# Kernel optimization log

Hardware: AMD Instinct MI355X
Metric: run time of the kernel (lower is better)

Reference implementation:

```python
"""Hybrid bidirectional encoder trunk: DEPTH interleaved layers alternating two token mixers.

Layer i uses mixer (i mod 2): 0 -> 2-D neighbourhood attention over the token grid,
1 -> multi-head latent attention (low-rank compressed KV, decoupled rotary key).
Every layer is one Mamba-style gated sub-layer with sandwich RMSNorm:
    h = RMSNorm_pre(x); [mixer inputs | z] = h @ W_in
    y = (mixer(...) * silu(z)) @ W_out;  x = x + RMSNorm_post(y)

Inputs: x (BATCH, SEQ, D_MODEL) float32, plus per-layer parameters stacked per mixer type.
Output: (BATCH, SEQ, D_MODEL).
"""
import jax
import jax.numpy as jnp
from jax import lax

D_MODEL = 2048
BATCH = 2
SEQ = 8192
DEPTH = 4

GRID_W = 64
N_MIXERS = 2
N_NA_LAYERS = (DEPTH + N_MIXERS - 1) // N_MIXERS
N_MLA_LAYERS = DEPTH // N_MIXERS
RMS_EPS = 1e-6

NA_HEADS = 16
NA_HEAD_DIM = 128
NA_WIDTH = NA_HEADS * NA_HEAD_DIM
NA_KH_MAX = 8
NA_KW = 16

MLA_HEADS = 16
Q_LORA_RANK = 512
KV_LORA_RANK = 512
QK_NOPE_DIM = 128
QK_ROPE_DIM = 64
QK_HEAD_DIM = QK_NOPE_DIM + QK_ROPE_DIM
V_HEAD_DIM = 128
MLA_WIDTH = MLA_HEADS * V_HEAD_DIM
MLA_IN_DIM = Q_LORA_RANK + KV_LORA_RANK + QK_ROPE_DIM + MLA_WIDTH
ROPE_THETA = 10000.0
Q_BLOCK = 128


def rms_norm(x, g):
    xf = x.astype(jnp.float32)
    y = xf * lax.rsqrt(jnp.mean(xf * xf, axis=-1, keepdims=True) + RMS_EPS)
    return (y * g.astype(jnp.float32)).astype(x.dtype)


def rope_tables(length):
    inv_freq = 1.0 / (ROPE_THETA ** (jnp.arange(0, QK_ROPE_DIM, 2, dtype=jnp.float32) / QK_ROPE_DIM))
    ang = jnp.arange(length, dtype=jnp.float32)[:, None] * inv_freq[None, :]
    return jnp.cos(ang), jnp.sin(ang)


def apply_rope(x, cos, sin):
    xf = x.astype(jnp.float32)
    x1, x2 = xf[..., 0::2], xf[..., 1::2]
    c, s = cos[None, :, None, :], sin[None, :, None, :]
    out = jnp.stack([x1 * c - x2 * s, x1 * s + x2 * c], axis=-1)
    return out.reshape(x.shape).astype(x.dtype)


def neighbourhood_attention(q, k, v, rpb):
    B, L, H, Dh = q.shape
    rows = L // GRID_W
    kh = min(NA_KH_MAX, rows)
    kw = NA_KW
    qg = q.reshape(B, rows, GRID_W, H, Dh)
    kg = k.reshape(B, rows, GRID_W, H, Dh)
    vg = v.reshape(B, rows, GRID_W, H, Dh)
    col = jnp.arange(GRID_W)
    col_start = jnp.clip(col - kw // 2, 0, GRID_W - kw)
    col_idx = col_start[:, None] + jnp.arange(kw)[None, :]
    dc = col_idx - col[:, None] + (kw - 1)
    scale = Dh ** -0.5

    def one_row(r):
        row_start = jnp.clip(r - kh // 2, 0, rows - kh)
        k_rows = lax.dynamic_slice_in_dim(kg, row_start, kh, axis=1)
        v_rows = lax.dynamic_slice_in_dim(vg, row_start, kh, axis=1)
        k_nb = jnp.take(k_rows, col_idx, axis=2)
        v_nb = jnp.take(v_rows, col_idx, axis=2)
        q_r = lax.dynamic_index_in_dim(qg, r, axis=1, keepdims=False)
        s = jnp.einsum('bqhd,bxqyhd->bhqxy', q_r, k_nb).astype(jnp.float32) * scale
        dr = row_start + jnp.arange(kh) - r + (NA_KH_MAX - 1)
        bias = rpb[:, dr[None, :, None], dc[:, None, :]]
        s = s + bias[None].astype(jnp.float32)
        p = jax.nn.softmax(s.reshape(B, H, GRID_W, kh * kw), axis=-1)
        p = p.reshape(B, H, GRID_W, kh, kw).astype(v.dtype)
        return jnp.einsum('bhqxy,bxqyhd->bqhd', p, v_nb)

    out = lax.map(one_row, jnp.arange(rows))
    return jnp.transpose(out, (1, 0, 2, 3, 4)).reshape(B, L, H * Dh)


def dense_attention(q, k, v, scale):
    B, L, H, Dq = q.shape
    Dv = v.shape[-1]
    nb = L // Q_BLOCK
    qb = jnp.transpose(q.reshape(B, nb, Q_BLOCK, H, Dq), (1, 0, 2, 3, 4))

    def one_block(qi):
        s = jnp.einsum('bqhd,bkhd->bhqk', qi, k).astype(jnp.float32) * scale
        p = jax.nn.softmax(s, axis=-1).astype(v.dtype)
        return jnp.einsum('bhqk,bkhd->bqhd', p, v)

    o = lax.map(one_block, qb)
    return jnp.transpose(o, (1, 0, 2, 3, 4)).reshape(B, L, H * Dv)


def na_mixer(h, w_in, rpb):
    B, L, _ = h.shape
    q, k, v, z = jnp.split(h @ w_in, 4, axis=-1)
    shp = (B, L, NA_HEADS, NA_HEAD_DIM)
    o = neighbourhood_attention(q.reshape(shp), k.reshape(shp), v.reshape(shp), rpb)
    return o, z


def mla_mixer(h, w_in, q_norm, w_q_b, kv_norm, w_kv_b):
    B, L, _ = h.shape
    splits = [Q_LORA_RANK, Q_LORA_RANK + KV_LORA_RANK, Q_LORA_RANK + KV_LORA_RANK + QK_ROPE_DIM]
    c_q, c_kv, k_rope, z = jnp.split(h @ w_in, splits, axis=-1)
    q = (rms_norm(c_q, q_norm) @ w_q_b).reshape(B, L, MLA_HEADS, QK_HEAD_DIM)
    kv = (rms_norm(c_kv, kv_norm) @ w_kv_b).reshape(B, L, MLA_HEADS, QK_NOPE_DIM + V_HEAD_DIM)
    cos, sin = rope_tables(L)
    q = jnp.concatenate([q[..., :QK_NOPE_DIM], apply_rope(q[..., QK_NOPE_DIM:], cos, sin)], axis=-1)
    k_r = apply_rope(k_rope[:, :, None, :], cos, sin)
    k = jnp.concatenate([kv[..., :QK_NOPE_DIM],
                         jnp.broadcast_to(k_r, (B, L, MLA_HEADS, QK_ROPE_DIM))], axis=-1)
    v = kv[..., QK_NOPE_DIM:]
    o = dense_attention(q, k, v, QK_HEAD_DIM ** -0.5)
    return o, z


def setup_inputs(seed: int = 0) -> dict:
    key = jax.random.key(seed)
    ks = jax.random.split(key, 13)

    def w(k, shape, fan_in):
        return jax.random.normal(k, shape, jnp.float32) * fan_in ** -0.5

    def gain(k, shape):
        return 1.0 + 0.05 * jax.random.normal(k, shape, jnp.float32)

    return {
        "x": jax.random.normal(ks[0], (BATCH, SEQ, D_MODEL), jnp.float32),
        "norm_pre": gain(ks[1], (DEPTH, D_MODEL)),
        "norm_post": gain(ks[2], (DEPTH, D_MODEL)),
        "na_w_in": w(ks[3], (N_NA_LAYERS, D_MODEL, 4 * NA_WIDTH), D_MODEL),
        "na_rpb": 0.1 * jax.random.normal(ks[4], (N_NA_LAYERS, NA_HEADS, 2 * NA_KH_MAX - 1, 2 * NA_KW - 1), jnp.float32),
        "na_w_out": w(ks[5], (N_NA_LAYERS, NA_WIDTH, D_MODEL), NA_WIDTH),
        "mla_w_in": w(ks[6], (N_MLA_LAYERS, D_MODEL, MLA_IN_DIM), D_MODEL),
        "mla_q_norm": gain(ks[7], (N_MLA_LAYERS, Q_LORA_RANK)),
        "mla_w_q_b": w(ks[8], (N_MLA_LAYERS, Q_LORA_RANK, MLA_HEADS * QK_HEAD_DIM), Q_LORA_RANK),
        "mla_kv_norm": gain(ks[9], (N_MLA_LAYERS, KV_LORA_RANK)),
        "mla_w_kv_b": w(ks[10], (N_MLA_LAYERS, KV_LORA_RANK, MLA_HEADS * (QK_NOPE_DIM + V_HEAD_DIM)), KV_LORA_RANK),
        "mla_w_out": w(ks[11], (N_MLA_LAYERS, MLA_WIDTH, D_MODEL), MLA_WIDTH),
    }


def reference(x, norm_pre, norm_post, na_w_in, na_rpb, na_w_out, mla_w_in, mla_q_norm,
              mla_w_q_b, mla_kv_norm, mla_w_kv_b, mla_w_out):
    for i in range(DEPTH):
        h = rms_norm(x, norm_pre[i])
        j = i // N_MIXERS
        if i % N_MIXERS == 0:
            o, z = na_mixer(h, na_w_in[j], na_rpb[j])
            w_out = na_w_out[j]
        else:
            o, z = mla_mixer(h, mla_w_in[j], mla_q_norm[j], mla_w_q_b[j], mla_kv_norm[j], mla_w_kv_b[j])
            w_out = mla_w_out[j]
        y = (o * jax.nn.silu(z)) @ w_out
        x = x + rms_norm(y, norm_post[i])
    return x
```

## Files before the change

kernel.hip:

```cpp
#include <hip/hip_runtime.h>
#include <hip/hip_cooperative_groups.h>
#include <cstdio>
#include <cstdint>
namespace cg = cooperative_groups;
__device__ __forceinline__ int opaque_tid() { int t = threadIdx.x; asm volatile("" : "+v"(t)); return t; }
namespace pg8 {
#define PG8_LAS __attribute__((address_space(3)))
typedef unsigned short bf16_t;
typedef short bf16x8 __attribute__((ext_vector_type(8)));
typedef float f32x4 __attribute__((ext_vector_type(4)));
typedef unsigned u32x4 __attribute__((ext_vector_type(4)));
constexpr int BM = 256, BK = 64, HALF = 128, HTB = HALF * BK * 2  , STAGE_BYTES = 8 * HTB, NXCD = 8, WGM = 8;

__host__ __device__ __forceinline__ int lds_byte(int r, int c) { const int st = (r >> 4) * 2 + (c >> 5), rr = r & 15, cc = c & 31, ob = rr * 64 + cc * 2; return st * 1024 + (ob ^ (((ob >> 9) & 1) << 5)); }
__host__ __device__ __forceinline__ void stage_rc(int b, int& R, int& C) { const int st = b / 1024, sb = b % 1024, swz = sb ^ (((sb >> 9) & 1) << 5); R = (st >> 1) * 16 + swz / 64; C = (st & 1) * 32 + (swz % 64) / 2; }
__host__ __device__ __forceinline__ int perm32(int rho) { const int n = rho >> 4, i = rho & 15; return 8 * (i >> 2) + 4 * n + (i & 3); }

struct Unit { int pm, pn; };
struct Gemm { const bf16_t* A; const bf16_t* Bt; int M, N, K; };

struct StaticOrder {
    int nM, nN, nwg, G, c;
    __host__ __device__ void init(int M, int N, int G_, int c_) { nM = M / BM; nN = N / BM; nwg = nM * nN; G = G_; c = c_; }
    __host__ __device__ bool next(int i, Unit& u) const {
        const long L = (long)i * G + c; if (L >= nwg) return false;
        int wgid = (int)L; { const int q = nwg / NXCD, r = nwg % NXCD, xcd = wgid % NXCD, off = wgid / NXCD; wgid = (xcd < r ? xcd * (q + 1) : r * (q + 1) + (xcd - r) * q) + off; }
        const int nig = WGM * nN, gid = wgid / nig, fm = gid * WGM, gsz = (nM - fm) < WGM ? (nM - fm) : WGM;
        u.pm = fm + ((wgid % nig) % gsz); u.pn = (wgid % nig) / gsz; return true;
    }
    __device__ __forceinline__ void a_ready(const Unit&) const {}
    __device__ __forceinline__ void done(const Unit&) const {}
};

__device__ __forceinline__ unsigned cvt_pk_bf16(float lo, float hi) { unsigned r; asm volatile("v_cvt_pk_bf16_f32 %0, %1, %2" : "=v"(r) : "v"(lo), "v"(hi)); return r; }
typedef float f32x2 __attribute__((ext_vector_type(2)));
__device__ __forceinline__ f32x2 gelu_pk(f32x2 v) {
    const f32x2 av = __builtin_elementwise_abs(v), d = av * 0.2316418882f + 1.0f;
    f32x2 t; t.x = __builtin_amdgcn_rcpf(d.x); t.y = __builtin_amdgcn_rcpf(d.y);
    f32x2 q = t * 0.5307027145f + (-0.7265760135f); q = q * t + 0.7107068705f; q = q * t + (-0.142248368f); q = q * t + 0.127414796f; q = q * t;
    const f32x2 s = (v * v) * (-0.72134752044f);
    f32x2 e; e.x = __builtin_amdgcn_exp2f(s.x); e.y = __builtin_amdgcn_exp2f(s.y);
    const f32x2 m = v * (q * e), r = v - m;
    f32x2 o; o.x = v.x < 0.f ? m.x : r.x; o.y = v.y < 0.f ? m.y : r.y; return o;
}

template <int ACT  > struct EpiBf16 {
    static constexpr bool PERM = true, AFTER_DRAIN = false; static_assert(ACT == 0 || ACT == 1, "EpiBf16: ACT is 0 (none) or 1 (gelu_pk)");
    bf16_t* O; int ldc; const float* bias; int split_cols; size_t split_stride; float scale0;
    __device__ __forceinline__ void operator()(const f32x4 (&acc)[2][2][4][2], const Unit& u, int wr, int wc, int fr, int fq) const {
        const int row0 = u.pm * BM + wr * 64 + fr; int colt = u.pn * BM; bf16_t* base = O;
        float sc = 1.f; if (split_cols) { const int t = colt / split_cols; base += (size_t)t * split_stride; colt -= t * split_cols; if (t == 0) sc = scale0; }
        const int col0 = colt + wc * 32 + 8 * fq, bcol0 = u.pn * BM + wc * 32 + 8 * fq;
        f32x4 bv[2][2];
#pragma unroll
        for (int bj = 0; bj < 2; ++bj)
#pragma unroll
            for (int n = 0; n < 2; ++n) bv[bj][n] = bias ? *(const f32x4*)(bias + bcol0 + bj * HALF + 4 * n) : (f32x4){0.f, 0.f, 0.f, 0.f};
#pragma unroll
        for (int ai = 0; ai < 2; ++ai)
#pragma unroll
            for (int m = 0; m < 4; ++m) { bf16_t* rowp = base + (size_t)(row0 + ai * HALF + m * 16) * ldc + col0;
#pragma unroll
                for (int bj = 0; bj < 2; ++bj) { f32x4 v0 = acc[ai][bj][m][0] + bv[bj][0], v1 = acc[ai][bj][m][1] + bv[bj][1];
                    if (ACT == 1) { f32x2 a = gelu_pk((f32x2){v0[0], v0[1]}), b = gelu_pk((f32x2){v0[2], v0[3]}), c = gelu_pk((f32x2){v1[0], v1[1]}), d = gelu_pk((f32x2){v1[2], v1[3]});
                        v0 = (f32x4){a.x, a.y, b.x, b.y}; v1 = (f32x4){c.x, c.y, d.x, d.y}; }
                    v0 = v0 * sc; v1 = v1 * sc; u32x4 w; w.x = cvt_pk_bf16(v0[0], v0[1]); w.y = cvt_pk_bf16(v0[2], v0[3]); w.z = cvt_pk_bf16(v1[0], v1[1]); w.w = cvt_pk_bf16(v1[2], v1[3]);
                    *(u32x4*)(rowp + bj * HALF) = w; } }
    }
};
template <class Epi, class Sched, bool ALIGN_EPI = false, bool SP2 = false>
__device__ __forceinline__ void gemm_phase(PG8_LAS unsigned char* lds, const Gemm g, const Sched& S, const Epi& E) {
    const int tid = opaque_tid(), wid = __builtin_amdgcn_readfirstlane(tid >> 6), lane = tid & 63, wr = wid >> 2, wc = wid & 3, fr = lane & 15, fq = lane >> 4;
    const int K = g.K, nt = K / BK;
    unsigned voffA[2], voffB[2];
#pragma unroll
    for (int i = 0; i < 2; ++i) { int R, C; stage_rc(tid * 16 + i * 8192, R, C); const int Rb = Epi::PERM ? ((R & ~31) + perm32(R & 31)) : R;
        voffA[i] = (unsigned)(R * BK + C) * 2u; voffB[i] = (unsigned)(Rb * BK + C) * 2u; }
    const size_t kstep = (size_t)(BK * 2);
    const size_t hstep = (size_t)HALF * K * 2;
    const size_t tstep = 2 * hstep;
    const size_t kstepA = (size_t)g.M * BK * 2;
    const size_t kstepB = (size_t)g.N * BK * 2, hstepB = (size_t)HALF * BK * 2, tstepB = 2 * hstepB;
    const unsigned ldsw = (unsigned)wid * 1024u;
    const int aoff = lds_byte(wr * 64 + fr, fq * 8), boff = lds_byte(wc * 32 + fr, fq * 8);
#define PG8_SA(b, h) (((b) * 2 + (h)) * HTB)
#define PG8_SB(b, h) ((4 + (b) * 2 + (h)) * HTB)
#define PG8_STAGE(bufoff, gbase, voff) do { _Pragma("unroll") for (int _i = 0; _i < 2; ++_i) \
        __builtin_amdgcn_global_load_lds((const unsigned*)((const char*)(gbase) + (voff)[_i]), (PG8_LAS unsigned*)(lds + (bufoff) + ldsw + _i * 8192), 16, 0, 0); } while (0)
#define PG8_LDA(dst, b, h) do { _Pragma("unroll") for (int m = 0; m < 4; ++m) _Pragma("unroll") for (int k = 0; k < 2; ++k) dst[m][k] = *(const PG8_LAS bf16x8*)(lds + PG8_SA(b, h) + aoff + m * 2048 + k * 1024); } while (0)
#define PG8_LDB(dst, b, h) do { _Pragma("unroll") for (int n = 0; n < 2; ++n) _Pragma("unroll") for (int k = 0; k < 2; ++k) dst[n][k] = *(const PG8_LAS bf16x8*)(lds + PG8_SB(b, h) + boff + n * 2048 + k * 1024); } while (0)
#define PG8_MMA(ai, bj, At, Bt) do { __builtin_amdgcn_s_setprio(1); _Pragma("unroll") for (int m = 0; m < 4; ++m) _Pragma("unroll") for (int n = 0; n < 2; ++n) _Pragma("unroll") for (int k = 0; k < 2; ++k) \
        acc[ai][bj][m][n] = __builtin_amdgcn_mfma_f32_16x16x32_bf16(Bt[n][k], At[m][k], acc[ai][bj][m][n], 0, 0, 0); __builtin_amdgcn_s_setprio(0); } while (0)
#define PG8_WAIT_V(n) asm volatile("s_waitcnt vmcnt(" #n ")" ::: "memory")
#define PG8_WAIT_L(n) asm volatile("s_waitcnt lgkmcnt(" #n ")" ::: "memory")
#define PG8_BAR __builtin_amdgcn_s_barrier()
#define PG8_SCHED __builtin_amdgcn_sched_barrier(0)
    Unit cur, nxt; int ui = 0;
    if (!S.next(0, cur)) return;
    f32x4 acc[2][2][4][2];
#pragma unroll
    for (int a = 0; a < 2; ++a)
#pragma unroll
        for (int b = 0; b < 2; ++b)
#pragma unroll
            for (int m = 0; m < 4; ++m)
#pragma unroll
                for (int n = 0; n < 2; ++n) acc[a][b][m][n] = (f32x4){0.f, 0.f, 0.f, 0.f};
    bf16x8 At[4][2], B0[2][2], B1[2][2];
    const char* cA = (const char*)g.A + (size_t)cur.pm * tstepB; const char* cB = (const char*)g.Bt + (size_t)cur.pn * tstepB;
    S.a_ready(cur);
    if constexpr (SP2) {
        PG8_STAGE(PG8_SB(0, 0), cB, voffB); PG8_STAGE(PG8_SB(0, 1), cB + hstepB, voffB); PG8_STAGE(PG8_SA(0, 0), cA, voffA); PG8_STAGE(PG8_SA(0, 1), cA + hstepB, voffA);
        if (wr == 1) PG8_BAR;
        PG8_WAIT_V(2); PG8_BAR;
        PG8_STAGE(PG8_SB(1, 0), cB + kstepB, voffB); PG8_STAGE(PG8_SA(1, 0), cA + kstepA, voffA); PG8_STAGE(PG8_SB(1, 1), cB + hstepB + kstepB, voffB);
        PG8_WAIT_V(6); PG8_BAR;
    } else {
        PG8_STAGE(PG8_SB(0, 0), cB, voffB); PG8_STAGE(PG8_SA(0, 0), cA, voffA); PG8_STAGE(PG8_SB(0, 1), cB + hstepB, voffB); PG8_STAGE(PG8_SA(0, 1), cA + hstepB, voffA);
        if (wr == 1) PG8_BAR;
        PG8_WAIT_V(4); PG8_BAR;
        PG8_STAGE(PG8_SB(1, 0), cB + kstepB, voffB); PG8_STAGE(PG8_SA(1, 0), cA + kstepA, voffA); PG8_STAGE(PG8_SB(1, 1), cB + hstepB + kstepB, voffB);
        PG8_WAIT_V(6); PG8_BAR;
    }
    for (;;) {
        const bool has_next = S.next(ui + 1, nxt);
        const char* nA = has_next ? (const char*)g.A + (size_t)nxt.pm * tstepB : cA; const char* nB = has_next ? (const char*)g.Bt + (size_t)nxt.pn * tstepB : cB;
        for (int t = 0; t < nt; t += 2) {
            const bool last = (t == nt - 2);
            const char* a1 = cA + (size_t)(t + 1) * kstepA;
            const char* a2 = last ? nA : cA + (size_t)(t + 2) * kstepA; const char* b2 = last ? nB : cB + (size_t)(t + 2) * kstepB;
            const char* a3 = a2 + kstepA; const char* b3 = b2 + kstepB;
            if (last && has_next) S.a_ready(nxt);
            if constexpr (SP2) {
            PG8_LDB(B0, 0, 0); PG8_LDB(B1, 0, 1); PG8_SCHED; PG8_LDA(At, 0, 0); PG8_STAGE(PG8_SA(1, 1), a1 + hstepB, voffA);
            PG8_WAIT_V(8); PG8_WAIT_L(0); PG8_BAR; PG8_MMA(0, 0, At, B0); PG8_MMA(0, 1, At, B1); PG8_BAR; PG8_SCHED;
            PG8_LDA(At, 0, 1); PG8_STAGE(PG8_SB(0, 0), b2, voffB); PG8_STAGE(PG8_SB(0, 1), b2 + hstepB, voffB); PG8_STAGE(PG8_SA(0, 0), a2, voffA);
            PG8_WAIT_V(8); PG8_WAIT_L(0); PG8_BAR; PG8_MMA(1, 0, At, B0); PG8_MMA(1, 1, At, B1); PG8_BAR; PG8_SCHED;
            PG8_LDB(B0, 1, 0); PG8_LDB(B1, 1, 1); PG8_SCHED; PG8_LDA(At, 1, 0); PG8_STAGE(PG8_SA(0, 1), a2 + hstepB, voffA);
            PG8_WAIT_V(8); PG8_WAIT_L(0); PG8_BAR; PG8_MMA(0, 0, At, B0); PG8_MMA(0, 1, At, B1); PG8_BAR; PG8_SCHED;
            PG8_LDA(At, 1, 1); PG8_STAGE(PG8_SB(1, 0), b3, voffB); PG8_STAGE(PG8_SB(1, 1), b3 + hstepB, voffB); PG8_STAGE(PG8_SA(1, 0), a3, voffA);
            PG8_WAIT_V(8); PG8_WAIT_L(0); PG8_BAR; PG8_MMA(1, 0, At, B0); PG8_MMA(1, 1, At, B1); PG8_BAR; PG8_SCHED;
            } else {
            PG8_LDB(B0, 0, 0); PG8_SCHED; PG8_LDA(At, 0, 0); PG8_STAGE(PG8_SA(1, 1), a1 + hstepB, voffA);
            PG8_WAIT_L(8); PG8_BAR; PG8_WAIT_L(0); PG8_MMA(0, 0, At, B0); PG8_BAR; PG8_SCHED;
            PG8_LDB(B1, 0, 1); PG8_STAGE(PG8_SB(0, 0), b2, voffB);
            PG8_BAR; PG8_WAIT_L(0); PG8_MMA(0, 1, At, B1); PG8_BAR;
            PG8_LDA(At, 0, 1); PG8_STAGE(PG8_SA(0, 0), a2, voffA);
            PG8_BAR; PG8_WAIT_L(0); PG8_MMA(1, 0, At, B0); PG8_BAR; PG8_SCHED;
            PG8_STAGE(PG8_SB(0, 1), b2 + hstepB, voffB);
            PG8_WAIT_V(6); PG8_BAR; PG8_MMA(1, 1, At, B1); PG8_BAR;
            PG8_LDB(B0, 1, 0); PG8_SCHED; PG8_LDA(At, 1, 0); PG8_STAGE(PG8_SA(0, 1), a2 + hstepB, voffA);
            PG8_WAIT_L(8); PG8_BAR; PG8_WAIT_L(0); PG8_MMA(0, 0, At, B0); PG8_BAR; PG8_SCHED;
            PG8_LDB(B1, 1, 1); PG8_STAGE(PG8_SB(1, 0), b3, voffB);
            PG8_BAR; PG8_WAIT_L(0); PG8_MMA(0, 1, At, B1); PG8_BAR;
            PG8_LDA(At, 1, 1); PG8_STAGE(PG8_SA(1, 0), a3, voffA);
            PG8_BAR; PG8_WAIT_L(0); PG8_MMA(1, 0, At, B0); PG8_BAR; PG8_SCHED;
            PG8_STAGE(PG8_SB(1, 1), b3 + hstepB, voffB);
            PG8_WAIT_V(6); PG8_BAR; PG8_MMA(1, 1, At, B1); PG8_BAR;
            }
        }
        if constexpr (ALIGN_EPI) { if (wr == 0) PG8_BAR; }
        if constexpr (!Epi::AFTER_DRAIN) { E(acc, cur, wr, wc, fr, fq); S.done(cur); }
        if (!has_next) break;
#pragma unroll
        for (int a = 0; a < 2; ++a)
#pragma unroll
            for (int b = 0; b < 2; ++b)
#pragma unroll
                for (int m = 0; m < 4; ++m)
#pragma unroll
                    for (int n = 0; n < 2; ++n) acc[a][b][m][n] = (f32x4){0.f, 0.f, 0.f, 0.f};
        cur = nxt; cA = nA; cB = nB; ++ui;
        if constexpr (ALIGN_EPI) { if (wr == 1) PG8_BAR; }
    }
    PG8_WAIT_V(0);
    if constexpr (!ALIGN_EPI) { if (wr == 0) PG8_BAR; }
    PG8_BAR;
    if constexpr (Epi::AFTER_DRAIN) { E.fused(acc, cur, wr, wc, fr, fq, lds, wid, lane); S.done(cur); }
#undef PG8_SA
#undef PG8_SB
#undef PG8_STAGE
#undef PG8_LDA
#undef PG8_LDB
#undef PG8_MMA
#undef PG8_WAIT_V
#undef PG8_WAIT_L
#undef PG8_BAR
#undef PG8_SCHED
}
}
#ifndef REP_CONV
#define REP_CONV 1
#endif
#ifndef REP_MID
#define REP_MID 1
#endif
#ifndef REP_SYNC
#define REP_SYNC 1
#endif
#ifndef REP_NA
#define REP_NA 1
#endif
#ifndef REP_MLA
#define REP_MLA 1
#endif
#ifndef REP_GEMM
#define REP_GEMM 1
#endif
#ifndef EN_GEMM
#define EN_GEMM 1
#endif
#ifndef EN_NA
#define EN_NA 1
#endif
#ifndef EN_MLA
#define EN_MLA 1
#endif
#ifndef EN_ROW
#define EN_ROW 1
#endif
#ifndef EN_PRO
#define EN_PRO 1
#endif
#ifndef EN_MID
#define EN_MID 1
#endif

constexpr int SEQ = 8192, BATCH = 2, DM = 2048, M_TOK = BATCH * SEQ, DEPTH = 4;
constexpr int NA_N = 8192, MLA_NP = 3328  , QB_N = 3072, KVB_N = 4096, LORA = 512;
constexpr float RMS_EPS = 1e-6f;
constexpr int NWAVES = 8;
#define LAS __attribute__((address_space(3)))
typedef unsigned short bf16_t;
typedef unsigned v4u __attribute__((ext_vector_type(4)));
typedef unsigned v2u __attribute__((ext_vector_type(2)));
typedef float f32x4 __attribute__((ext_vector_type(4)));

__device__ __forceinline__ float bf2f(unsigned h) { return __uint_as_float(h << 16); }
__device__ __forceinline__ unsigned f2bf(float f) { unsigned u = __float_as_uint(f); return (u + 0x7fffu + ((u >> 16) & 1u)) >> 16; }
__device__ __forceinline__ unsigned pk2(float lo, float hi) { return f2bf(lo) | (f2bf(hi) << 16); }
__device__ __forceinline__ float wave_sum(float v) {
    v += __uint_as_float(__builtin_amdgcn_mov_dpp(__float_as_uint(v), 0xB1, 0xF, 0xF, true));
    v += __uint_as_float(__builtin_amdgcn_mov_dpp(__float_as_uint(v), 0x4E, 0xF, 0xF, true));
    v += __uint_as_float(__builtin_amdgcn_mov_dpp(__float_as_uint(v), 0x141, 0xF, 0xF, true));
    v += __uint_as_float(__builtin_amdgcn_mov_dpp(__float_as_uint(v), 0x140, 0xF, 0xF, true));
    { auto rr = __builtin_amdgcn_permlane16_swap(__float_as_uint(v), __float_as_uint(v), false, false); v = __uint_as_float(rr[0]) + __uint_as_float(rr[1]); }
    { auto rr = __builtin_amdgcn_permlane32_swap(__float_as_uint(v), __float_as_uint(v), false, false); v = __uint_as_float(rr[0]) + __uint_as_float(rr[1]); }
    return v;
}
#define LDS_WAIT() asm volatile("s_waitcnt lgkmcnt(0)" ::: "memory")

constexpr size_t MiB = 1u << 20;
constexpr size_t WS_COS = 1 * MiB, WS_SIN = 2 * MiB;
constexpr size_t WS_A_WIN = 4 * MiB, WS_A_WOUT = 36 * MiB;
constexpr size_t WS_B_WIN = 44 * MiB, WS_B_WQB = 57 * MiB, WS_B_WKVB = 60 * MiB, WS_B_WOUT = 64 * MiB;
constexpr size_t WS_H = 72 * MiB;
constexpr size_t WS_BIG = 136 * MiB;
constexpr size_t WS_QKVZ = WS_BIG;
constexpr size_t WS_WINO = WS_BIG, WS_Q = 240 * MiB, WS_KV = 336 * MiB, WS_CQN = 464 * MiB, WS_CKVN = 480 * MiB, WS_KR = 496 * MiB;
constexpr size_t WS_Y = WS_BIG;
constexpr size_t WS_B_WIN2 = 498 * MiB;
constexpr size_t WS_END = 511 * MiB;

namespace att {
using bf16x8 = __attribute__((ext_vector_type(8))) short;
using s16x4  = __attribute__((ext_vector_type(4))) short;
using f32x16 = __attribute__((ext_vector_type(16))) float;
using u32x4  = __attribute__((ext_vector_type(4))) unsigned;
constexpr int NW = 8, QBLK = 32, KVBLK = 64;
constexpr int SHM_V = 16384, SHM_KN = 16384, SHM_KR = 8192;
constexpr int L_V = 0, L_KN = 2 * SHM_V, L_KR = L_KN + 2 * SHM_KN, L_WS = L_KR + 2 * SHM_KR, L_RPB = L_WS + NW * 64 * 4, L_END = L_RPB + 4096;
#define KSWZ(row, colB) ((row) * 256 + ((colB) ^ (((row) & 15) << 4)))
#define RSWZ(row, colB) ((row) * 128 + ((colB) ^ ((((row) >> 1) & 7) << 4)))
#define SBAR() __builtin_amdgcn_sched_barrier(0)
__device__ __forceinline__ int crow(int r, int hi) { return (r & 3) + 8 * (r >> 2) + 4 * hi; }
__device__ __forceinline__ unsigned cvtpk(float lo, float hi) {
  unsigned r; asm volatile("v_cvt_pk_bf16_f32 %0, %1, %2" : "=v"(r) : "v"(lo), "v"(hi)); return r;
}
constexpr float THR = 8.f;
__device__ __forceinline__ void partialSM(f32x16& p0, f32x16& p1, float& m_reg, float& mn, float& alpha, const float C, const float THRS) {
  float pmax = p0[0];
#pragma unroll
  for (int r = 1; r < 16; ++r) pmax = fmaxf(pmax, p0[r]);
#pragma unroll
  for (int r = 0; r < 16; ++r) pmax = fmaxf(pmax, p1[r]);
  { auto rr = __builtin_amdgcn_permlane32_swap(__float_as_uint(pmax), __float_as_uint(pmax), false, false);
    pmax = fmaxf(__uint_as_float(rr[0]), __uint_as_float(rr[1])); }
  if (__builtin_expect(__all(pmax - m_reg <= THRS), 1)) { mn = m_reg; alpha = 1.f; }
  else { mn = fmaxf(m_reg, pmax); alpha = __builtin_amdgcn_exp2f((m_reg - mn) * C); m_reg = mn; }
  float mnC = -mn * C;
#pragma unroll
  for (int r = 0; r < 16; ++r) p0[r] = fmaf(p0[r], C, mnC);
#pragma unroll
  for (int r = 0; r < 16; ++r) p1[r] = fmaf(p1[r], C, mnC);
#pragma unroll
  for (int r = 0; r < 16; ++r) p0[r] = __builtin_amdgcn_exp2f(p0[r]);
}
__device__ __forceinline__ void finishSM(f32x16& p0, f32x16& p1, float alpha, float& l_reg, bf16x8& pa0, bf16x8& pa1, bf16x8& pa2, bf16x8& pa3) {
#pragma unroll
  for (int r = 0; r < 16; ++r) p1[r] = __builtin_amdgcn_exp2f(p1[r]);
  float ps = 0;
#pragma unroll
  for (int r = 0; r < 16; ++r) ps += p0[r];
#pragma unroll
  for (int r = 0; r < 16; ++r) ps += p1[r];
  { auto rr = __builtin_amdgcn_permlane32_swap(__float_as_uint(ps), __float_as_uint(ps), false, false);
    ps = __uint_as_float(rr[0]) + __uint_as_float(rr[1]); }
  l_reg = l_reg * alpha + ps;
#define PK4(P, BASE, OUT) do { unsigned a0 = cvtpk(P[BASE + 0], P[BASE + 1]), a1 = cvtpk(P[BASE + 2], P[BASE + 3]);   \
    unsigned b0 = cvtpk(P[BASE + 4], P[BASE + 5]), b1 = cvtpk(P[BASE + 6], P[BASE + 7]);                              \
    auto r0 = __builtin_amdgcn_permlane32_swap(a0, b0, false, false); auto r1 = __builtin_amdgcn_permlane32_swap(a1, b1, false, false); \
    u32x4 w = {r0[0], r1[0], r0[1], r1[1]}; OUT = *reinterpret_cast<bf16x8*>(&w); } while (0)
  PK4(p0, 0, pa0); PK4(p0, 8, pa1); PK4(p1, 0, pa2); PK4(p1, 8, pa3);
#undef PK4
}
__device__ __forceinline__ int v_st(int k, int c) { const int kk = (k & ~0xC) | ((k & 4) << 1) | ((k & 8) >> 1); return ((kk >> 3) * 4 + (c >> 5)) * 512 + ((kk & 7) * 32 + (c & 31)) * 2; }
__device__ __forceinline__ int v_rd_base(int lane) { return ((lane & 3) << 3) | (((lane >> 2) & 3) << 6) | (((lane >> 4) & 1) << 5) | (((lane >> 5) & 1) << 8); }
constexpr int v_rd_off(int d0, int ks, int half) { return d0 * 512 + ks * 4096 + half * 2048; }
template <int OFF> __device__ __forceinline__ s16x4 tr_read(int vb) {
  s16x4 r; asm volatile("ds_read_b64_tr_b16 %0, %1 offset:%2" : "=&v"(r) : "v"(vb), "i"(OFF) : "memory"); return r;
}
template <int D0> __device__ __forceinline__ void pv_one(f32x16& od, int vb, bf16x8 pa0, bf16x8 pa1, bf16x8 pa2, bf16x8 pa3) {
  const s16x4 l0 = tr_read<v_rd_off(D0, 0, 0)>(vb), h0 = tr_read<v_rd_off(D0, 0, 1)>(vb), l1 = tr_read<v_rd_off(D0, 1, 0)>(vb), h1 = tr_read<v_rd_off(D0, 1, 1)>(vb);
  const s16x4 l2 = tr_read<v_rd_off(D0, 2, 0)>(vb), h2 = tr_read<v_rd_off(D0, 2, 1)>(vb), l3 = tr_read<v_rd_off(D0, 3, 0)>(vb), h3 = tr_read<v_rd_off(D0, 3, 1)>(vb);
  asm volatile("s_waitcnt lgkmcnt(0)" ::: "memory"); SBAR();
#define PK(L, H) (bf16x8){L[0], L[1], L[2], L[3], H[0], H[1], H[2], H[3]}
  od = __builtin_amdgcn_mfma_f32_32x32x16_bf16(pa0, PK(l0, h0), od, 0, 0, 0);
  od = __builtin_amdgcn_mfma_f32_32x32x16_bf16(pa1, PK(l1, h1), od, 0, 0, 0);
  od = __builtin_amdgcn_mfma_f32_32x32x16_bf16(pa2, PK(l2, h2), od, 0, 0, 0);
  od = __builtin_amdgcn_mfma_f32_32x32x16_bf16(pa3, PK(l3, h3), od, 0, 0, 0);
#undef PK
}
__device__ __forceinline__ void pv_d0(f32x16* o, int vb, bf16x8 pa0, bf16x8 pa1, bf16x8 pa2, bf16x8 pa3) {
  pv_one<0>(o[0], vb, pa0, pa1, pa2, pa3); pv_one<1>(o[1], vb, pa0, pa1, pa2, pa3); pv_one<2>(o[2], vb, pa0, pa1, pa2, pa3); pv_one<3>(o[3], vb, pa0, pa1, pa2, pa3);
}

template <bool MLA>
__device__ __forceinline__ void attn_unit(char* lds, const bf16_t* __restrict__ Qp, const bf16_t* __restrict__ Knp, const bf16_t* __restrict__ Vp,
                                          const bf16_t* __restrict__ Krp, const bf16_t* __restrict__ Zp, bf16_t* __restrict__ Op, const int NT,
                                          const int R0, const int r0row, const float* __restrict__ rpb_h,
                                          const float* __restrict__ cs_tab, const float* __restrict__ sn_tab, const int pos0) {
  constexpr int LDQ = MLA ? QB_N : NA_N, LDK = MLA ? KVB_N : NA_N, LDZ = MLA ? MLA_NP : NA_N, NQ = MLA ? 12 : 8;
  constexpr float SCALE = MLA ? 0.07216878364870322f : 0.08838834764831845f;
  constexpr float C = SCALE * 1.4426950408889634f, THRS = THR / SCALE;
  const int tid = opaque_tid(), wid = __builtin_amdgcn_readfirstlane(tid >> 6), lane = tid & 63, r32 = lane & 31, hi = lane >> 5;
  float* wsf = (float*)(lds + L_WS) + wid * 64; float* li_l = wsf; float* al_l = wsf + 32;
  float* tab = (float*)(lds + L_RPB) + 256;
  float m_reg = -1e30f, l_reg = 0.f; f32x16 o[4] = {}; bf16x8 qr[NQ];
  const bf16_t* Qw = Qp + (long)(wid * QBLK + r32) * LDQ + hi * 8;
#pragma unroll
  for (int d0 = 0; d0 < 8; ++d0) qr[d0] = *reinterpret_cast<const bf16x8*>(Qw + d0 * 16);
  if constexpr (MLA) {
    const int pos = pos0 + wid * QBLK + r32;
#pragma unroll
    for (int d0 = 0; d0 < 4; ++d0) {
      const u32x4 raw = *reinterpret_cast<const u32x4*>(Qw + 128 + d0 * 16);
      const int i0 = d0 * 8 + hi * 4;
      const f32x4 cc = *reinterpret_cast<const f32x4*>(cs_tab + pos * 32 + i0), ss = *reinterpret_cast<const f32x4*>(sn_tab + pos * 32 + i0);
      u32x4 w;
#pragma unroll
      for (int p = 0; p < 4; ++p) { const float x1 = bf2f(raw[p] & 0xffffu), x2 = bf2f(raw[p] >> 16); w[p] = cvtpk(x1 * cc[p] - x2 * ss[p], x1 * ss[p] + x2 * cc[p]); }
      qr[8 + d0] = *reinterpret_cast<bf16x8*>(&w);
    }
  } else {
    for (int i = tid; i < 15 * 31; i += NW * 64) tab[i] = rpb_h[i] * (1.0f / SCALE);
  }
  const int sr = tid >> 4, sc = (tid & 15) * 8, vst0 = v_st(sr, sc), vst1 = v_st(32 + sr, sc);
  const int krow = tid >> 3, kcol = (tid & 7) * 8;
  const int vb0 = (int)(uintptr_t)(lds + L_V) + v_rd_base(lane);
  bf16x8 vs0, vs1, ks0, ks1, kr0;
#define SLOAD(k0) do { vs0 = *reinterpret_cast<const bf16x8*>(&Vp[(long)((k0) + sr) * LDK + sc]); vs1 = *reinterpret_cast<const bf16x8*>(&Vp[(long)((k0) + 32 + sr) * LDK + sc]); \
    ks0 = *reinterpret_cast<const bf16x8*>(&Knp[(long)((k0) + sr) * LDK + sc]); ks1 = *reinterpret_cast<const bf16x8*>(&Knp[(long)((k0) + 32 + sr) * LDK + sc]); \
    if constexpr (MLA) kr0 = *reinterpret_cast<const bf16x8*>(&Krp[(long)((k0) + krow) * 64 + kcol]); } while (0)
#define SWRITE(b) do { *(bf16x8*)(lds + L_V + (b) * SHM_V + vst0) = vs0; *(bf16x8*)(lds + L_V + (b) * SHM_V + vst1) = vs1; \
    *(bf16x8*)(lds + L_KN + (b) * SHM_KN + KSWZ(sr, sc * 2)) = ks0; *(bf16x8*)(lds + L_KN + (b) * SHM_KN + KSWZ(32 + sr, sc * 2)) = ks1; \
    if constexpr (MLA) *(bf16x8*)(lds + L_KR + (b) * SHM_KR + RSWZ(krow, kcol * 2)) = kr0; } while (0)
  const int rq = r0row + (wid >> 1), cq = 32 * (wid & 1) + r32;
  const int rs = min(max(rq - 4, 0), 120), cs = min(max(cq - 8, 0), 48);
  SLOAD(0); SWRITE(0); __syncthreads();
  for (int j = 0; j < NT; ++j) {
    const int b = j & 1;
    if (j + 1 < NT) SLOAD((j + 1) * KVBLK);
    bool active = true;
    if constexpr (!MLA) { const int R = R0 + j; active = (R >= rs) && (R < rs + 8); }
    if (active) {
      f32x16 p0 = {}, p1 = {};
      const char* Ks = lds + L_KN + b * SHM_KN;
#pragma unroll
      for (int d0 = 0; d0 < 8; ++d0) { const int cb = d0 * 32 + hi * 16;
        const bf16x8 b0 = *reinterpret_cast<const bf16x8*>(Ks + KSWZ(r32, cb));
        const bf16x8 b1 = *reinterpret_cast<const bf16x8*>(Ks + KSWZ(32 + r32, cb));
        p0 = __builtin_amdgcn_mfma_f32_32x32x16_bf16(b0, qr[d0], p0, 0, 0, 0);
        p1 = __builtin_amdgcn_mfma_f32_32x32x16_bf16(b1, qr[d0], p1, 0, 0, 0); }
      if constexpr (MLA) {
        const char* Kr = lds + L_KR + b * SHM_KR;
#pragma unroll
        for (int d0 = 0; d0 < 4; ++d0) { const int cb = d0 * 32 + hi * 16;
          const bf16x8 b0 = *reinterpret_cast<const bf16x8*>(Kr + RSWZ(r32, cb));
          const bf16x8 b1 = *reinterpret_cast<const bf16x8*>(Kr + RSWZ(32 + r32, cb));
          p0 = __builtin_amdgcn_mfma_f32_32x32x16_bf16(b0, qr[8 + d0], p0, 0, 0, 0);
          p1 = __builtin_amdgcn_mfma_f32_32x32x16_bf16(b1, qr[8 + d0], p1, 0, 0, 0); }
      } else {
        const int dr = R0 + j - rq + 7; const float* tb = tab + dr * 31 - cq + 15;
#pragma unroll
        for (int r = 0; r < 16; ++r) { const int kc = crow(r, hi);
          const float b0 = tb[kc], b1 = tb[kc + 32];
          p0[r] = ((unsigned)(kc - cs) < 16u) ? p0[r] + b0 : -INFINITY;
          p1[r] = ((unsigned)(kc + 32 - cs) < 16u) ? p1[r] + b1 : -INFINITY; }
      }
      float mn, alpha; bf16x8 pa0, pa1, pa2, pa3;
      partialSM(p0, p1, m_reg, mn, alpha, C, THRS);
      finishSM(p0, p1, alpha, l_reg, pa0, pa1, pa2, pa3);
      if (__any(alpha < 1.f)) { if (hi == 0) al_l[r32] = alpha; asm volatile("s_waitcnt lgkmcnt(0)" ::: "memory");
#pragma unroll
        for (int d = 0; d < 4; ++d)
#pragma unroll
          for (int r = 0; r < 16; ++r) o[d][r] *= al_l[crow(r, hi)]; }
      SBAR();
      pv_d0(o, vb0 + b * SHM_V, pa0, pa1, pa2, pa3);
    }
    if (j + 1 < NT) SWRITE(b ^ 1);
    __syncthreads();
  }
  if (hi == 0) li_l[r32] = l_reg; asm volatile("s_waitcnt lgkmcnt(0)" ::: "memory");
  float rli[16];
#pragma unroll
  for (int r = 0; r < 16; ++r) rli[r] = __builtin_amdgcn_rcpf(li_l[crow(r, hi)]);
  { unsigned zr[16][4];
#pragma unroll
    for (int r = 0; r < 16; ++r) { const long trow = wid * QBLK + crow(r, hi);
#pragma unroll
      for (int d0 = 0; d0 < 4; ++d0) zr[r][d0] = Zp[trow * LDZ + d0 * 32 + r32]; }
    asm volatile("s_waitcnt vmcnt(0)" ::: "memory"); SBAR();
#pragma unroll
    for (int r = 0; r < 16; ++r) { const long trow = wid * QBLK + crow(r, hi);
#pragma unroll
      for (int d0 = 0; d0 < 4; ++d0) { const float z = bf2f(zr[r][d0]); const float v = o[d0][r] * rli[r];
        const float g = v * z * __builtin_amdgcn_rcpf(1.f + __expf(-z));
        Op[((size_t)(d0 >> 1) * M_TOK + trow) * 64 + (d0 & 1) * 32 + r32] = (bf16_t)f2bf(g); } } }
  __syncthreads();
#undef SLOAD
#undef SWRITE
}
constexpr int P_V = 0, P_KN = 3 * SHM_V, P_KR = P_KN + 3 * SHM_KN, P_WS = P_KR + 3 * SHM_KR, P_END = P_WS + NW * 64 * 4;
__device__ __forceinline__ void glds16(const void* gsrc, unsigned lds_dst) { unsigned keep;
  asm volatile("s_mov_b32 %0, m0\n\ts_mov_b32 m0, %2\n\ts_nop 0\n\tglobal_load_lds_dwordx4 %1, off\n\ts_mov_b32 m0, %0" : "=&s"(keep) : "v"(gsrc), "s"(lds_dst) : "memory"); }
__device__ __forceinline__ void glds16s(const void* sbase, unsigned voff, unsigned lds_dst) { unsigned keep;
  asm volatile("s_mov_b32 %0, m0\n\ts_mov_b32 m0, %2\n\ts_nop 0\n\tglobal_load_lds_dwordx4 %1, %3\n\ts_mov_b32 m0, %0" : "=&s"(keep) : "v"(voff), "s"(lds_dst), "s"(sbase) : "memory"); }
#define WAIT_BAR(N) asm volatile("s_waitcnt vmcnt(" #N ") lgkmcnt(0)\n\ts_barrier" ::: "memory")
__device__ __forceinline__ void qkt192(f32x16& p0, f32x16& p1, const char* Ks, const char* Kr, const bf16x8* qr, int r32, int hi) {
  p0 = f32x16{}; p1 = f32x16{};
#pragma unroll
  for (int d0 = 0; d0 < 8; ++d0) { const int cb = d0 * 32 + hi * 16;
    const bf16x8 b0 = *reinterpret_cast<const bf16x8*>(Ks + KSWZ(r32, cb));
    const bf16x8 b1 = *reinterpret_cast<const bf16x8*>(Ks + KSWZ(32 + r32, cb));
    p0 = __builtin_amdgcn_mfma_f32_32x32x16_bf16(b0, qr[d0], p0, 0, 0, 0);
    p1 = __builtin_amdgcn_mfma_f32_32x32x16_bf16(b1, qr[d0], p1, 0, 0, 0); }
#pragma unroll
  for (int d0 = 0; d0 < 4; ++d0) { const int cb = d0 * 32 + hi * 16;
    const bf16x8 b0 = *reinterpret_cast<const bf16x8*>(Kr + RSWZ(r32, cb));
    const bf16x8 b1 = *reinterpret_cast<const bf16x8*>(Kr + RSWZ(32 + r32, cb));
    p0 = __builtin_amdgcn_mfma_f32_32x32x16_bf16(b0, qr[8 + d0], p0, 0, 0, 0);
    p1 = __builtin_amdgcn_mfma_f32_32x32x16_bf16(b1, qr[8 + d0], p1, 0, 0, 0); }
}


typedef short v4i16_t __attribute__((ext_vector_type(4)));
typedef __attribute__((address_space(3))) const char* lds_cptr;
__device__ __forceinline__ s16x4 vtr(lds_cptr p) { return __builtin_bit_cast(s16x4, __builtin_amdgcn_ds_read_tr16_b64_v4i16((__attribute__((address_space(3))) v4i16_t*)p)); }
#define MX3(a, b, c) __builtin_fmaxf(__builtin_fmaxf((a), (b)), (c))
__device__ __forceinline__ void qkt192n(f32x16& p0, f32x16& p1, const char* Ks, const char* Kr, const bf16x8* qr, const f32x16& negm, int r32, int hi) {
#pragma unroll
  for (int d0 = 0; d0 < 8; ++d0) { const int cb = d0 * 32 + hi * 16;
    const bf16x8 b0 = *reinterpret_cast<const bf16x8*>(Ks + KSWZ(r32, cb));
    const bf16x8 b1 = *reinterpret_cast<const bf16x8*>(Ks + KSWZ(32 + r32, cb));
    if (d0 == 0) { p0 = __builtin_amdgcn_mfma_f32_32x32x16_bf16(b0, qr[0], negm, 0, 0, 0); p1 = __builtin_amdgcn_mfma_f32_32x32x16_bf16(b1, qr[0], negm, 0, 0, 0); }
    else { p0 = __builtin_amdgcn_mfma_f32_32x32x16_bf16(b0, qr[d0], p0, 0, 0, 0); p1 = __builtin_amdgcn_mfma_f32_32x32x16_bf16(b1, qr[d0], p1, 0, 0, 0); } }
#pragma unroll
  for (int d0 = 0; d0 < 4; ++d0) { const int cb = d0 * 32 + hi * 16;
    const bf16x8 b0 = *reinterpret_cast<const bf16x8*>(Kr + RSWZ(r32, cb));
    const bf16x8 b1 = *reinterpret_cast<const bf16x8*>(Kr + RSWZ(32 + r32, cb));
    p0 = __builtin_amdgcn_mfma_f32_32x32x16_bf16(b0, qr[8 + d0], p0, 0, 0, 0);
    p1 = __builtin_amdgcn_mfma_f32_32x32x16_bf16(b1, qr[8 + d0], p1, 0, 0, 0); }
}
__device__ __forceinline__ float rowmax32(const f32x16& p0, const f32x16& p1) {
  float a = MX3(p0[0], p0[1], p1[0]), b = MX3(p0[2], p0[3], p1[1]); a = MX3(a, p1[2], p1[3]);
#pragma unroll
  for (int r = 4; r < 16; r += 4) { a = MX3(a, p0[r], p0[r + 1]); b = MX3(b, p0[r + 2], p0[r + 3]); a = MX3(a, p1[r], p1[r + 1]); b = MX3(b, p1[r + 2], p1[r + 3]); }
  float m = __builtin_fmaxf(a, b);
  auto rr = __builtin_amdgcn_permlane32_swap(__float_as_uint(m), __float_as_uint(m), false, false);
  return __builtin_fmaxf(__uint_as_float(rr[0]), __uint_as_float(rr[1]));
}
__device__ __forceinline__ void finishSMn(f32x16& p0, f32x16& p1, float& l_reg, bf16x8& pa0, bf16x8& pa1, bf16x8& pa2, bf16x8& pa3) {
#pragma unroll
  for (int r = 0; r < 16; ++r) p1[r] = __builtin_amdgcn_exp2f(p1[r]);
  float ps = 0, ps2 = 0;
#pragma unroll
  for (int r = 0; r < 16; ++r) ps += p0[r];
#pragma unroll
  for (int r = 0; r < 16; ++r) ps2 += p1[r];
  ps += ps2;
  { auto rr = __builtin_amdgcn_permlane32_swap(__float_as_uint(ps), __float_as_uint(ps), false, false);
    ps = __uint_as_float(rr[0]) + __uint_as_float(rr[1]); }
  l_reg += ps;
#define PK4(P, BASE, OUT) do { unsigned a0 = cvtpk(P[BASE + 0], P[BASE + 1]), a1 = cvtpk(P[BASE + 2], P[BASE + 3]);   \
    unsigned b0 = cvtpk(P[BASE + 4], P[BASE + 5]), b1 = cvtpk(P[BASE + 6], P[BASE + 7]);                              \
    auto r0 = __builtin_amdgcn_permlane32_swap(a0, b0, false, false); auto r1 = __builtin_amdgcn_permlane32_swap(a1, b1, false, false); \
    u32x4 w = {r0[0], r1[0], r0[1], r1[1]}; OUT = *reinterpret_cast<bf16x8*>(&w); } while (0)
  PK4(p0, 0, pa0); PK4(p0, 8, pa1); PK4(p1, 0, pa2); PK4(p1, 8, pa3);
#undef PK4
}
__device__ __forceinline__ void mla_unit(char* lds, const bf16_t* __restrict__ Qp, const bf16_t* __restrict__ Knp, const bf16_t* __restrict__ Vp,
                                         const bf16_t* __restrict__ Krp, const bf16_t* __restrict__ Zp, bf16_t* __restrict__ Op, const int NT,
                                         const float* __restrict__ cs_tab, const float* __restrict__ sn_tab, const int pos0,
                                         const bf16_t* nKnp, const bf16_t* nVp, const bf16_t* nKrp, const bool first, const bool has_next) {
  constexpr int LDQ = QB_N, LDK = 256, LDZ = 256;
  constexpr float SCALE = 0.07216878364870322f;
  constexpr float C = SCALE * 1.4426950408889634f, THRS = THR / SCALE;
  const int tid = opaque_tid(), wid = __builtin_amdgcn_readfirstlane(tid >> 6), lane = tid & 63, r32 = lane & 31, hi = lane >> 5;
  float* wsf = (float*)(lds + P_WS) + wid * 64; float* li_l = wsf; float* al_l = wsf + 32;
  const unsigned lds0 = (unsigned)(uintptr_t)lds;
  const int pk = (wid & 3) + 8 * (wid >> 2);
  const int krow_n = 4 * pk + (lane >> 4);
  const unsigned kn_off = (unsigned)(krow_n * LDK + (((lane & 15) ^ (krow_n & 15)) << 3)) * 2u;
  const int krow_r = 8 * wid + (lane >> 3);
  const unsigned kr_off = (unsigned)(krow_r * 64 + (((lane & 7) ^ ((krow_r >> 1) & 7)) << 3)) * 2u;
  const int vst_ = 2 * wid + (lane >> 5), vkk = (vst_ >> 2) * 8 + ((lane >> 2) & 7), vkey = (vkk & ~0xC) | ((vkk & 4) << 1) | ((vkk & 8) >> 1), vcol = (vst_ & 3) * 32 + (lane & 3) * 8;
  const unsigned v_off = (unsigned)(vkey * LDK + vcol) * 2u;
  const unsigned kn_dst = lds0 + P_KN + pk * 1024, kr_dst = lds0 + P_KR + wid * 1024, v_dst = lds0 + P_V + wid * 1024;
#define DMA_K(t, slot) do { const bf16_t* s_ = Knp + (long)(t) * (KVBLK * LDK); const unsigned d_ = (unsigned)__builtin_amdgcn_readfirstlane(kn_dst + (slot) * SHM_KN); \
    glds16s(s_, kn_off, d_); glds16s(s_ + 16 * LDK, kn_off, d_ + 4096); glds16s(Krp + (long)(t) * (KVBLK * 64), kr_off, (unsigned)__builtin_amdgcn_readfirstlane(kr_dst + (slot) * SHM_KR)); } while (0)
#define DMA_V(t, slot) do { const bf16_t* s_ = Vp + (long)(t) * (KVBLK * LDK); const unsigned d_ = (unsigned)__builtin_amdgcn_readfirstlane(v_dst + (slot) * SHM_V); \
    glds16s(s_, v_off, d_); glds16s(s_ + 32 * LDK, v_off, d_ + 8192); } while (0)
#define DMA_K2(KB, RB, t, slot) do { const bf16_t* s_ = (KB) + (long)(t) * (KVBLK * LDK); const unsigned d_ = (unsigned)__builtin_amdgcn_readfirstlane(kn_dst + (slot) * SHM_KN); \
    glds16s(s_, kn_off, d_); glds16s(s_ + 16 * LDK, kn_off, d_ + 4096); glds16s((RB) + (long)(t) * (KVBLK * 64), kr_off, (unsigned)__builtin_amdgcn_readfirstlane(kr_dst + (slot) * SHM_KR)); } while (0)
#define DMA_V2(VB, t, slot) do { const bf16_t* s_ = (VB) + (long)(t) * (KVBLK * LDK); const unsigned d_ = (unsigned)__builtin_amdgcn_readfirstlane(v_dst + (slot) * SHM_V); \
    glds16s(s_, v_off, d_); glds16s(s_ + 32 * LDK, v_off, d_ + 8192); } while (0)
  if (first) { DMA_K(0, 0); DMA_V(0, 0); DMA_K(1, 1); DMA_V(1, 1); DMA_K(2, 2); }
  float l_reg = 0.f; f32x16 o[4] = {}; bf16x8 qr[12];
  const bf16_t* Qw = Qp + (long)(wid * QBLK + r32) * LDQ + hi * 8;
#pragma unroll
  for (int d0 = 0; d0 < 8; ++d0) { const u32x4 raw = *reinterpret_cast<const u32x4*>(Qw + d0 * 16); u32x4 w;
#pragma unroll
    for (int p = 0; p < 4; ++p) w[p] = cvtpk(bf2f(raw[p] & 0xffffu) * C, bf2f(raw[p] >> 16) * C);
    qr[d0] = *reinterpret_cast<bf16x8*>(&w); }
  { const int pos = pos0 + wid * QBLK + r32;
#pragma unroll
    for (int d0 = 0; d0 < 4; ++d0) {
      const u32x4 raw = *reinterpret_cast<const u32x4*>(Qw + 128 + d0 * 16);
      const int i0 = d0 * 8 + hi * 4;
      const f32x4 cc = *reinterpret_cast<const f32x4*>(cs_tab + pos * 32 + i0) * C, ss = *reinterpret_cast<const f32x4*>(sn_tab + pos * 32 + i0) * C;
      u32x4 w;
#pragma unroll
      for (int p = 0; p < 4; ++p) { const float x1 = bf2f(raw[p] & 0xffffu), x2 = bf2f(raw[p] >> 16); w[p] = cvtpk(x1 * cc[p] - x2 * ss[p], x1 * ss[p] + x2 * cc[p]); }
      qr[8 + d0] = *reinterpret_cast<bf16x8*>(&w);
    } }
  f32x16 pA0, pA1, pB0, pB1; bf16x8 pa0, pa1, pa2, pa3;
  constexpr float THRL = THR * 1.4426950408889634f;
  float mhat = 0.f; f32x16 negm = f32x16{}; asm volatile("" : "+v"(negm));
  const lds_cptr vp0 = (lds_cptr)lds + P_V + v_rd_base(lane);
  const lds_cptr kn0 = (lds_cptr)lds + P_KN, kr0 = (lds_cptr)lds + P_KR;
#define NEWMAX(P0, P1, FORCE) do { const float rm = rowmax32(P0, P1); resc = false; \
    if ((FORCE) || __builtin_expect(__any(rm > THRL), 0)) { const float dl = (FORCE) ? rm : __builtin_fmaxf(rm, 0.f); mhat += dl; \
      _Pragma("unroll") for (int r = 0; r < 16; ++r) { P0[r] -= dl; P1[r] -= dl; } \
      _Pragma("unroll") for (int r = 0; r < 16; ++r) negm[r] = -mhat; asm volatile("" : "+v"(negm)); \
      const float f = __builtin_amdgcn_exp2f(-dl); l_reg *= f; if (hi == 0) al_l[r32] = f; resc = true; } } while (0)
#define NEWMAX_TAIL(P0, P1, RM) do { resc = false; \
    if (__builtin_expect(__any((RM) > THRL), 0)) { const float dl = __builtin_fmaxf((RM), 0.f); mhat += dl; \
      _Pragma("unroll") for (int r = 0; r < 16; ++r) { P0[r] -= dl; P1[r] -= dl; } \
      _Pragma("unroll") for (int r = 0; r < 16; ++r) negm[r] = -mhat; asm volatile("" : "+v"(negm)); \
      const float f = __builtin_amdgcn_exp2f(-dl); l_reg *= f; if (hi == 0) al_l[r32] = f; resc = true; } } while (0)
#define RESC() do { if (resc) { asm volatile("s_waitcnt lgkmcnt(0)" ::: "memory"); \
    _Pragma("unroll") for (int d = 0; d < 4; ++d) _Pragma("unroll") for (int r = 0; r < 16; ++r) o[d][r] *= al_l[crow(r, hi)]; } } while (0)
#define EXP16(P) do { _Pragma("unroll") for (int r = 0; r < 16; ++r) P[r] = __builtin_amdgcn_exp2f(P[r]); } while (0)
#define PIN(x) asm volatile("" : "+v"(x))
#define LDSV(T, p) (*(const __attribute__((address_space(3))) T*)(p))
#define KLD1(G, F) do { const int D_ = (G) >> 1, W_ = (G) & 1; \
    if (D_ < 8) { F = LDSV(bf16x8, kn0 + kso + KSWZ(32 * W_ + r32, D_ * 32 + hi * 16)); } \
    else { F = LDSV(bf16x8, kr0 + kro + RSWZ(32 * W_ + r32, (D_ - 8) * 32 + hi * 16)); } } while (0)
#define VLD(H, F) do { F[0] = vtr(vp0 + vso + v_rd_off((H) & 3, (H) >> 2, 0)); F[1] = vtr(vp0 + vso + v_rd_off((H) & 3, (H) >> 2, 1)); } while (0)
#define PSWAP(A0, A1, B0, B1, OUT) do { auto r0_ = __builtin_amdgcn_permlane32_swap(A0, B0, false, false); auto r1_ = __builtin_amdgcn_permlane32_swap(A1, B1, false, false); \
    u32x4 w_ = {r0_[0], r1_[0], r0_[1], r1_[1]}; OUT = __builtin_bit_cast(bf16x8, w_); } while (0)
  bool resc = false; float sum0 = 0.f;
#define HALF0(P0) do { sum0 = 0.f; _Pragma("unroll") for (int r = 0; r < 16; ++r) sum0 += P0[r]; \
    { unsigned a0_ = cvtpk(P0[0], P0[1]), a1_ = cvtpk(P0[2], P0[3]), b0_ = cvtpk(P0[4], P0[5]), b1_ = cvtpk(P0[6], P0[7]); PSWAP(a0_, a1_, b0_, b1_, pa0); } \
    { unsigned a0_ = cvtpk(P0[8], P0[9]), a1_ = cvtpk(P0[10], P0[11]), b0_ = cvtpk(P0[12], P0[13]), b1_ = cvtpk(P0[14], P0[15]); PSWAP(a0_, a1_, b0_, b1_, pa1); } } while (0)
#define DMA_PIECE(i, j) do { \
    if ((i) < 2) { if ((j) + 2 < NT) { const bf16_t* s_ = Vp + (long)((j) + 2) * (KVBLK * LDK) + (i) * 32 * LDK; glds16s(s_, v_off, (unsigned)__builtin_amdgcn_readfirstlane(v_dst + s2 * SHM_V + (i) * 8192)); } } \
    else if ((i) < 4) { if ((j) + 3 < NT) { const bf16_t* s_ = Knp + (long)((j) + 3) * (KVBLK * LDK) + ((i) - 2) * 16 * LDK; glds16s(s_, kn_off, (unsigned)__builtin_amdgcn_readfirstlane(kn_dst + s0 * SHM_KN + ((i) - 2) * 4096)); } } \
    else { if ((j) + 3 < NT) glds16s(Krp + (long)((j) + 3) * (KVBLK * 64), kr_off, (unsigned)__builtin_amdgcn_readfirstlane(kr_dst + s0 * SHM_KR)); } } while (0)
  WAIT_BAR(10);
  qkt192n(pA0, pA1, (const char*)lds + P_KN, (const char*)lds + P_KR, qr, negm, r32, hi); NEWMAX(pA0, pA1, true); EXP16(pA0); HALF0(pA0);
  int s0 = 0, s1 = 1, s2 = 2;
#define STEP(PC0, PC1, PN0, PN1, j) do { \
    if ((j) + 2 < NT) WAIT_BAR(5); else WAIT_BAR(2); \
    const int kso = s1 * SHM_KN, kro = s1 * SHM_KR, vso = s0 * SHM_V; \
    bf16x8 kf[5]; s16x4 vf[4][2]; unsigned ca0, ca1, cb0, cb1; float sumA = sum0; \
    SBAR(); KLD1(0, kf[0]); KLD1(1, kf[1]); KLD1(2, kf[2]); KLD1(3, kf[3]); SBAR(); \
    _Pragma("unroll") for (int g = 0; g < 24; ++g) { const int d = g >> 1, w = g & 1; \
      if (g + 4 < 24) KLD1(g + 4, kf[(g + 4) % 5]); \
      if (g == 21) { VLD(0, vf[0]); } if (g == 22) { VLD(1, vf[1]); } if (g == 23) { VLD(2, vf[2]); } \
      if (w == 0) PN0 = __builtin_amdgcn_mfma_f32_32x32x16_bf16(kf[g % 5], qr[d], (d == 0) ? negm : PN0, 0, 0, 0); \
      else        PN1 = __builtin_amdgcn_mfma_f32_32x32x16_bf16(kf[g % 5], qr[d], (d == 0) ? negm : PN1, 0, 0, 0); \
      if (g < 16) { PC1[g] = __builtin_amdgcn_exp2f(PC1[g]); if (g >= 1) sumA += PC1[g - 1]; PIN(sumA); } \
      if (g == 16) { sumA += PC1[15]; PIN(sumA); } \
      if (g == 9) { ca0 = cvtpk(PC1[0], PC1[1]); ca1 = cvtpk(PC1[2], PC1[3]); } \
      if (g == 10) { cb0 = cvtpk(PC1[4], PC1[5]); cb1 = cvtpk(PC1[6], PC1[7]); } \
      if (g == 11) { PSWAP(ca0, ca1, cb0, cb1, pa2); PIN(pa2); } \
      if (g == 17) { ca0 = cvtpk(PC1[8], PC1[9]); ca1 = cvtpk(PC1[10], PC1[11]); } \
      if (g == 18) { cb0 = cvtpk(PC1[12], PC1[13]); cb1 = cvtpk(PC1[14], PC1[15]); } \
      if (g == 19) { PSWAP(ca0, ca1, cb0, cb1, pa3); PIN(pa3); } \
      if (g == 20) { auto rr_ = __builtin_amdgcn_permlane32_swap(__float_as_uint(sumA), __float_as_uint(sumA), false, false); \
                     l_reg += __uint_as_float(rr_[0]) + __uint_as_float(rr_[1]); PIN(l_reg); } \
      SBAR(); } \
    sum0 = 0.f; SBAR(); \
    _Pragma("unroll") for (int h = 0; h < 16; ++h) { \
      if (h + 3 < 16) VLD(h + 3, vf[(h + 3) & 3]); \
      if (h < 5) DMA_PIECE(h, j); \
      { const bf16x8 vb_ = (bf16x8){vf[h & 3][0][0], vf[h & 3][0][1], vf[h & 3][0][2], vf[h & 3][0][3], vf[h & 3][1][0], vf[h & 3][1][1], vf[h & 3][1][2], vf[h & 3][1][3]}; \
        const bf16x8 pa_ = (h >> 2) == 0 ? pa0 : (h >> 2) == 1 ? pa1 : (h >> 2) == 2 ? pa2 : pa3; \
        o[h & 3] = __builtin_amdgcn_mfma_f32_32x32x16_bf16(pa_, vb_, o[h & 3], 0, 0, 0); } \
      if (h >= 4 && h < 12) { PN0[2 * h - 8] = __builtin_amdgcn_exp2f(PN0[2 * h - 8]); PN0[2 * h - 7] = __builtin_amdgcn_exp2f(PN0[2 * h - 7]); if (h >= 5) { sum0 += PN0[2 * h - 10]; sum0 += PN0[2 * h - 9]; } PIN(PN0); PIN(sum0); } \
      if (h == 12) { sum0 += PN0[14]; sum0 += PN0[15]; PIN(sum0); } \
      if (h == 8) { ca0 = cvtpk(PN0[0], PN0[1]); ca1 = cvtpk(PN0[2], PN0[3]); } \
      if (h == 9) { cb0 = cvtpk(PN0[4], PN0[5]); cb1 = cvtpk(PN0[6], PN0[7]); } \
      if (h == 10) { PSWAP(ca0, ca1, cb0, cb1, pa0); PIN(pa0); } \
      if (h == 12) { ca0 = cvtpk(PN0[8], PN0[9]); ca1 = cvtpk(PN0[10], PN0[11]); } \
      if (h == 13) { cb0 = cvtpk(PN0[12], PN0[13]); cb1 = cvtpk(PN0[14], PN0[15]); } \
      if (h == 14) { PSWAP(ca0, ca1, cb0, cb1, pa1); PIN(pa1); } \
      SBAR(); \
      if (h == 3) { NEWMAX(PN0, PN1, false); SBAR(); } } \
    RESC(); { const int t_ = s0; s0 = s1; s1 = s2; s2 = t_; } } while (0)
  int j = 0;
  for (; j + 2 < NT; j += 2) { STEP(pA0, pA1, pB0, pB1, j); STEP(pB0, pB1, pA0, pA1, j + 1); }
  STEP(pA0, pA1, pB0, pB1, j);
  WAIT_BAR(0);
  { EXP16(pB1); float s_ = sum0;
#pragma unroll
    for (int r = 0; r < 16; ++r) s_ += pB1[r];
    auto rr_ = __builtin_amdgcn_permlane32_swap(__float_as_uint(s_), __float_as_uint(s_), false, false); l_reg += __uint_as_float(rr_[0]) + __uint_as_float(rr_[1]);
    { unsigned a0_ = cvtpk(pB1[0], pB1[1]), a1_ = cvtpk(pB1[2], pB1[3]), b0_ = cvtpk(pB1[4], pB1[5]), b1_ = cvtpk(pB1[6], pB1[7]); PSWAP(a0_, a1_, b0_, b1_, pa2); }
    { unsigned a0_ = cvtpk(pB1[8], pB1[9]), a1_ = cvtpk(pB1[10], pB1[11]), b0_ = cvtpk(pB1[12], pB1[13]), b1_ = cvtpk(pB1[14], pB1[15]); PSWAP(a0_, a1_, b0_, b1_, pa3); } }
  SBAR();
  pv_d0(o, (int)(lds0 + P_V) + v_rd_base(lane) + s0 * SHM_V, pa0, pa1, pa2, pa3);
  asm volatile("s_waitcnt lgkmcnt(0)\n\ts_barrier" ::: "memory");
  if (has_next) { DMA_K2(nKnp, nKrp, 0, 0); DMA_V2(nVp, 0, 0); DMA_K2(nKnp, nKrp, 1, 1); DMA_V2(nVp, 1, 1); DMA_K2(nKnp, nKrp, 2, 2); }
  if (hi == 0) li_l[r32] = l_reg; asm volatile("s_waitcnt lgkmcnt(0)" ::: "memory");
  float rli[16];
#pragma unroll
  for (int r = 0; r < 16; ++r) rli[r] = __builtin_amdgcn_rcpf(li_l[crow(r, hi)]);
  { unsigned zr[16][4];
#pragma unroll
    for (int r = 0; r < 16; ++r) { const long trow = wid * QBLK + crow(r, hi);
#pragma unroll
      for (int d0 = 0; d0 < 4; ++d0) zr[r][d0] = Zp[trow * LDZ + d0 * 32 + r32]; }
    asm volatile("s_waitcnt vmcnt(0)" ::: "memory"); SBAR();
#pragma unroll
    for (int r = 0; r < 16; ++r) { const long trow = wid * QBLK + crow(r, hi);
#pragma unroll
      for (int d0 = 0; d0 < 4; ++d0) { const float z = bf2f(zr[r][d0]); const float v = o[d0][r] * rli[r];
        const float g = v * z * __builtin_amdgcn_rcpf(1.f + __expf(-z));
        Op[((size_t)(d0 >> 1) * M_TOK + trow) * 64 + (d0 & 1) * 32 + r32] = (bf16_t)f2bf(g); } } }
  asm volatile("s_waitcnt vmcnt(0) lgkmcnt(0)\n\ts_barrier" ::: "memory");
#undef DMA_K
#undef DMA_V
#undef DMA_K2
#undef DMA_V2
#undef RESC
#undef STEP
#undef NEWMAX
#undef NEWMAX_TAIL
#undef EXP16
#undef PIN
#undef LDSV
#undef KLD1
#undef VLD
#undef PSWAP
#undef HALF0
#undef DMA_PIECE
}
#undef WAIT_BAR
#undef MX3
__device__ __forceinline__ void na_unit(char* lds, const bf16_t* __restrict__ Qp, const bf16_t* __restrict__ Knp, const bf16_t* __restrict__ Vp,
                                        const bf16_t* __restrict__ Zp, bf16_t* __restrict__ Op, const int NT, const int R0, const int r0row, const float* __restrict__ rpb_h) {
  constexpr int LDQ = NA_N, LDK = NA_N, LDZ = NA_N;
  constexpr float SCALE = 0.08838834764831845f;
  constexpr float C = SCALE * 1.4426950408889634f, THRS = THR / SCALE;
  constexpr int N_TAB = P_WS + NW * 64 * 4;
  const int tid = opaque_tid(), wid = __builtin_amdgcn_readfirstlane(tid >> 6), lane = tid & 63, r32 = lane & 31, hi = lane >> 5;
  float* wsf = (float*)(lds + P_WS) + wid * 64; float* li_l = wsf; float* al_l = wsf + 32;
  float* tab = (float*)(lds + N_TAB) + 256;
  const unsigned lds0 = (unsigned)(uintptr_t)lds;
  const int pk = (wid & 3) + 8 * (wid >> 2);
  const int krow_n = 4 * pk + (lane >> 4);
  const unsigned kn_off = (unsigned)(krow_n * LDK + (((lane & 15) ^ (krow_n & 15)) << 3)) * 2u;
  const int vst_ = 2 * wid + (lane >> 5), vkk = (vst_ >> 2) * 8 + ((lane >> 2) & 7), vkey = (vkk & ~0xC) | ((vkk & 4) << 1) | ((vkk & 8) >> 1), vcol = (vst_ & 3) * 32 + (lane & 3) * 8;
  const unsigned v_off = (unsigned)(vkey * LDK + vcol) * 2u;
  const unsigned kn_dst = lds0 + P_KN + pk * 1024, v_dst = lds0 + P_V + wid * 1024;
#define DMA_T(t, slot) do { const bf16_t* sk_ = Knp + (long)(t) * (KVBLK * LDK); const bf16_t* sv_ = Vp + (long)(t) * (KVBLK * LDK); \
    const unsigned dk_ = (unsigned)__builtin_amdgcn_readfirstlane(kn_dst + (slot) * SHM_KN), dv_ = (unsigned)__builtin_amdgcn_readfirstlane(v_dst + (slot) * SHM_V); \
    glds16s(sk_, kn_off, dk_); glds16s(sk_ + 16 * LDK, kn_off, dk_ + 4096); glds16s(sv_, v_off, dv_); glds16s(sv_ + 32 * LDK, v_off, dv_ + 8192); } while (0)
  DMA_T(0, 0); DMA_T(1, 1);
  float m_reg = -1e30f, l_reg = 0.f; f32x16 o[4] = {}; bf16x8 qr[8];
  const bf16_t* Qw = Qp + (long)(wid * QBLK + r32) * LDQ + hi * 8;
#pragma unroll
  for (int d0 = 0; d0 < 8; ++d0) qr[d0] = *reinterpret_cast<const bf16x8*>(Qw + d0 * 16);
  for (int i = tid; i < 15 * 31; i += NW * 64) tab[i] = rpb_h[i] * (1.0f / SCALE);
  const int vb0 = (int)(lds0 + P_V) + v_rd_base(lane);
  const int rq = r0row + (wid >> 1), cq = 32 * (wid & 1) + r32;
  const int rs = min(max(rq - 4, 0), 120), cs = min(max(cq - 8, 0), 48);
  int s0 = 0, s2 = 2;
  for (int j = 0; j < NT; ++j) {
    if (j + 1 < NT) asm volatile("s_waitcnt vmcnt(4) lgkmcnt(0)\n\ts_barrier" ::: "memory"); else asm volatile("s_waitcnt vmcnt(0) lgkmcnt(0)\n\ts_barrier" ::: "memory");
    if (j + 2 < NT) DMA_T(j + 2, s2);
    const int R = R0 + j;
    if ((R >= rs) && (R < rs + 8)) {
      f32x16 p0 = {}, p1 = {};
      const char* Ks = lds + P_KN + s0 * SHM_KN;
#pragma unroll
      for (int d0 = 0; d0 < 8; ++d0) { const int cb = d0 * 32 + hi * 16;
        const bf16x8 b0 = *reinterpret_cast<const bf16x8*>(Ks + KSWZ(r32, cb));
        const bf16x8 b1 = *reinterpret_cast<const bf16x8*>(Ks + KSWZ(32 + r32, cb));
        p0 = __builtin_amdgcn_mfma_f32_32x32x16_bf16(b0, qr[d0], p0, 0, 0, 0);
        p1 = __builtin_amdgcn_mfma_f32_32x32x16_bf16(b1, qr[d0], p1, 0, 0, 0); }
      { const int dr = R - rq + 7; const float* tb = tab + dr * 31 - cq + 15;
#pragma unroll
        for (int r = 0; r < 16; ++r) { const int kc = crow(r, hi);
          const float b0 = tb[kc], b1 = tb[kc + 32];
          p0[r] = ((unsigned)(kc - cs) < 16u) ? p0[r] + b0 : -INFINITY;
          p1[r] = ((unsigned)(kc + 32 - cs) < 16u) ? p1[r] + b1 : -INFINITY; } }
      float mn, alpha; bf16x8 pa0, pa1, pa2, pa3;
      partialSM(p0, p1, m_reg, mn, alpha, C, THRS);
      finishSM(p0, p1, alpha, l_reg, pa0, pa1, pa2, pa3);
      if (__any(alpha < 1.f)) { if (hi == 0) al_l[r32] = alpha; asm volatile("s_waitcnt lgkmcnt(0)" ::: "memory");
#pragma unroll
        for (int d = 0; d < 4; ++d)
#pragma unroll
          for (int r = 0; r < 16; ++r) o[d][r] *= al_l[crow(r, hi)]; }
      SBAR();
      pv_d0(o, vb0 + s0 * SHM_V, pa0, pa1, pa2, pa3);
    }
    s0 = (s0 == 2) ? 0 : s0 + 1; s2 = (s2 == 2) ? 0 : s2 + 1;
  }
  if (hi == 0) li_l[r32] = l_reg; asm volatile("s_waitcnt lgkmcnt(0)" ::: "memory");
  float rli[16];
#pragma unroll
  for (int r = 0; r < 16; ++r) rli[r] = __builtin_amdgcn_rcpf(li_l[crow(r, hi)]);
  { unsigned zr[16][4];
#pragma unroll
    for (int r = 0; r < 16; ++r) { const long trow = wid * QBLK + crow(r, hi);
#pragma unroll
      for (int d0 = 0; d0 < 4; ++d0) zr[r][d0] = Zp[trow * LDZ + d0 * 32 + r32]; }
    asm volatile("s_waitcnt vmcnt(0)" ::: "memory"); SBAR();
#pragma unroll
    for (int r = 0; r < 16; ++r) { const long trow = wid * QBLK + crow(r, hi);
#pragma unroll
      for (int d0 = 0; d0 < 4; ++d0) { const float z = bf2f(zr[r][d0]); const float v = o[d0][r] * rli[r];
        const float g = v * z * __builtin_amdgcn_rcpf(1.f + __expf(-z));
        Op[((size_t)(d0 >> 1) * M_TOK + trow) * 64 + (d0 & 1) * 32 + r32] = (bf16_t)f2bf(g); } } }
  asm volatile("s_waitcnt vmcnt(0) lgkmcnt(0)\n\ts_barrier" ::: "memory");
#undef DMA_T
}
__device__ __forceinline__ void na_unit3(char* lds, const bf16_t* __restrict__ Qp, const bf16_t* __restrict__ Knp, const bf16_t* __restrict__ Vp,
                                         const bf16_t* __restrict__ Zp, bf16_t* __restrict__ Op, const int NT, const int R0, const int r0row, const float* __restrict__ rpb_h) {
  constexpr int LDQ = 256, LDK = 256, LDZ = 256;
  constexpr float SCALE = 0.08838834764831845f;
  constexpr float C = SCALE * 1.4426950408889634f;
  constexpr float THRL = THR * 1.4426950408889634f;
  constexpr int N_V = 0, N_KN = 4 * SHM_V, N_WS = N_KN + 4 * SHM_KN, N_TAB = N_WS + NW * 64 * 4;
  const int tid = opaque_tid(), wid = __builtin_amdgcn_readfirstlane(tid >> 6), lane = tid & 63, r32 = lane & 31, hi = lane >> 5;
  float* wsf = (float*)(lds + N_WS) + wid * 64; float* li_l = wsf; float* al_l = wsf + 32;
  float* tab = (float*)(lds + N_TAB) + 256;
  const unsigned lds0 = (unsigned)(uintptr_t)lds;
  const int pk = (wid & 3) + 8 * (wid >> 2);
  const int krow_n = 4 * pk + (lane >> 4);
  const unsigned kn_off = (unsigned)(krow_n * LDK + (((lane & 15) ^ (krow_n & 15)) << 3)) * 2u;
  const int vst_ = 2 * wid + (lane >> 5), vkk = (vst_ >> 2) * 8 + ((lane >> 2) & 7), vkey = (vkk & ~0xC) | ((vkk & 4) << 1) | ((vkk & 8) >> 1), vcol = (vst_ & 3) * 32 + (lane & 3) * 8;
  const unsigned v_off = (unsigned)(vkey * LDK + vcol) * 2u;
  const unsigned kn_dst = lds0 + N_KN + pk * 1024, v_dst = lds0 + N_V + wid * 1024;
#define DMA_T(t, slot) do { const bf16_t* sk_ = Knp + (long)(t) * (KVBLK * LDK); const bf16_t* sv_ = Vp + (long)(t) * (KVBLK * LDK); \
    const unsigned dk_ = (unsigned)__builtin_amdgcn_readfirstlane(kn_dst + (slot) * SHM_KN), dv_ = (unsigned)__builtin_amdgcn_readfirstlane(v_dst + (slot) * SHM_V); \
    glds16s(sk_, kn_off, dk_); glds16s(sk_ + 16 * LDK, kn_off, dk_ + 4096); glds16s(sv_, v_off, dv_); glds16s(sv_ + 32 * LDK, v_off, dv_ + 8192); } while (0)
  DMA_T(0, 0); DMA_T(1, 1); DMA_T(2, 2);
  float l_reg = 0.f; f32x16 o[4] = {}; bf16x8 qr[8];
  const bf16_t* Qw = Qp + (long)(wid * QBLK + r32) * LDQ + hi * 8;
#pragma unroll
  for (int d0 = 0; d0 < 8; ++d0) { const u32x4 raw = *reinterpret_cast<const u32x4*>(Qw + d0 * 16); u32x4 w;
#pragma unroll
    for (int p = 0; p < 4; ++p) w[p] = cvtpk(bf2f(raw[p] & 0xffffu) * C, bf2f(raw[p] >> 16) * C);
    qr[d0] = *reinterpret_cast<bf16x8*>(&w); }
  for (int i = tid; i < 15 * 31; i += NW * 64) tab[i] = rpb_h[i] * 1.4426950408889634f;
  const int rot = 16 * (wid & 1);
  const lds_cptr vp0 = (lds_cptr)lds + N_V + v_rd_base(lane) + rot * 256; const lds_cptr kn0 = (lds_cptr)lds + N_KN;
  const int rq = r0row + (wid >> 1), cq = 32 * (wid & 1) + r32;
  const int rs = min(max(rq - 4, 0), 120), cs = min(max(cq - 8, 0), 48);
  const int t_lo = rs - R0;
  f32x16 pA0, pA1, pB0, pB1; bf16x8 pa0, pa1, pa2, pa3;
  float mhat = 0.f; f32x16 negm = f32x16{}; asm volatile("" : "+v"(negm));
  bool resc = false; float sum0 = 0.f;
#define MX3(a, b, c) __builtin_fmaxf(__builtin_fmaxf((a), (b)), (c))
#define WAIT_BAR0() asm volatile("s_waitcnt vmcnt(0) lgkmcnt(0)\n\ts_barrier" ::: "memory")
#define WAIT_BAR4() asm volatile("s_waitcnt vmcnt(4) lgkmcnt(0)\n\ts_barrier" ::: "memory")
#define NEWMAX(P0, P1, FORCE) do { float rm; { float a_ = MX3(P0[0], P0[1], P1[0]), b_ = MX3(P0[2], P0[3], P1[1]); a_ = MX3(a_, P1[2], P1[3]); \
      _Pragma("unroll") for (int r = 4; r < 16; r += 4) { a_ = MX3(a_, P0[r], P0[r + 1]); b_ = MX3(b_, P0[r + 2], P0[r + 3]); } a_ = MX3(a_, P1[4], P1[5]); b_ = MX3(b_, P1[6], P1[7]); rm = __builtin_fmaxf(a_, b_); \
      auto rr_ = __builtin_amdgcn_permlane32_swap(__float_as_uint(rm), __float_as_uint(rm), false, false); rm = __builtin_fmaxf(__uint_as_float(rr_[0]), __uint_as_float(rr_[1])); } resc = false; \
    if ((FORCE) || __builtin_expect(__any(rm > THRL), 0)) { const float dl = (FORCE) ? rm : __builtin_fmaxf(rm, 0.f); mhat += dl; \
      _Pragma("unroll") for (int r = 0; r < 16; ++r) { P0[r] -= dl; if (r < 8) P1[r] -= dl; } \
      _Pragma("unroll") for (int r = 0; r < 16; ++r) negm[r] = -mhat; asm volatile("" : "+v"(negm)); \
      const float f = __builtin_amdgcn_exp2f(-dl); l_reg *= f; if (hi == 0) al_l[r32] = f; resc = true; } } while (0)
#define RESC() do { if (resc) { asm volatile("s_waitcnt lgkmcnt(0)" ::: "memory"); \
    _Pragma("unroll") for (int d = 0; d < 4; ++d) _Pragma("unroll") for (int r = 0; r < 16; ++r) o[d][r] *= al_l[crow(r, hi)]; } } while (0)
#define EXP16(P) do { _Pragma("unroll") for (int r = 0; r < 16; ++r) P[r] = __builtin_amdgcn_exp2f(P[r]); } while (0)
#define PIN(x) asm volatile("" : "+v"(x))
#define KLDN(G, F) do { F = *(const __attribute__((address_space(3))) bf16x8*)(kn0 + kso + KSWZ(32 * ((G) & 1) + r32 + rot, ((G) >> 1) * 32 + hi * 16)); } while (0)
#define VLDN(H, F) do { F[0] = vtr(vp0 + vso + v_rd_off((H) & 3, (H) >> 2, 0)); F[1] = vtr(vp0 + vso + v_rd_off((H) & 3, (H) >> 2, 1)); } while (0)
#define PSWAP(A0, A1, B0, B1, OUT) do { auto r0_ = __builtin_amdgcn_permlane32_swap(A0, B0, false, false); auto r1_ = __builtin_amdgcn_permlane32_swap(A1, B1, false, false); \
    u32x4 w_ = {r0_[0], r1_[0], r0_[1], r1_[1]}; OUT = __builtin_bit_cast(bf16x8, w_); } while (0)
#define HALF0(P0) do { sum0 = 0.f; _Pragma("unroll") for (int r = 0; r < 16; ++r) sum0 += P0[r]; \
    { unsigned a0_ = cvtpk(P0[0], P0[1]), a1_ = cvtpk(P0[2], P0[3]), b0_ = cvtpk(P0[4], P0[5]), b1_ = cvtpk(P0[6], P0[7]); PSWAP(a0_, a1_, b0_, b1_, pa0); } \
    { unsigned a0_ = cvtpk(P0[8], P0[9]), a1_ = cvtpk(P0[10], P0[11]), b0_ = cvtpk(P0[12], P0[13]), b1_ = cvtpk(P0[14], P0[15]); PSWAP(a0_, a1_, b0_, b1_, pa1); } } while (0)
#define MASKB(P0, P1, T, ON) do { const int dr_ = R0 + (T) - rq + 7; int x_ = 4 * hi + rot - cq; asm volatile("" : "+v"(x_));     \
    const float* tb_ = tab + dr_ * 31 + 15 + x_; const int y_ = (ON) ? (x_ + cq - cs) : 4096; \
    float bb_[24];     \
    _Pragma("unroll") for (int r = 0; r < 16; ++r) bb_[r] = tb_[(r & 3) + 8 * (r >> 2)]; \
    _Pragma("unroll") for (int r = 0; r < 8; ++r) bb_[16 + r] = tb_[(r & 3) + 8 * (r >> 2) + 32]; \
    _Pragma("unroll") for (int r = 0; r < 24; ++r) asm volatile("" : "+v"(bb_[r])); \
    _Pragma("unroll") for (int r = 0; r < 16; ++r) { const int kr_ = (r & 3) + 8 * (r >> 2); \
      P0[r] = ((unsigned)(kr_ + y_) < 16u) ? P0[r] + bb_[r] : -INFINITY; if (r < 8) P1[r] = ((unsigned)(kr_ + 32 + y_) < 16u) ? P1[r] + bb_[16 + r] : -INFINITY; } } while (0)
#define QK_PLAIN(P0, P1, KSO) do { const int kso = (KSO); bf16x8 kf[5]; KLDN(0, kf[0]); KLDN(1, kf[1]); KLDN(2, kf[2]); KLDN(3, kf[3]); SBAR(); \
    _Pragma("unroll") for (int g = 0; g < 16; ++g) { const int d = g >> 1; if (g + 4 < 16) KLDN(g + 4, kf[(g + 4) % 5]); \
      if ((g & 1) == 0) P0 = __builtin_amdgcn_mfma_f32_32x32x16_bf16(kf[g % 5], qr[d], (d == 0) ? negm : P0, 0, 0, 0); \
      else              P1 = __builtin_amdgcn_mfma_f32_32x32x16_bf16(kf[g % 5], qr[d], (d == 0) ? negm : P1, 0, 0, 0); SBAR(); } } while (0)
#define PV_GAP(h) do { if ((h) + 3 < 12) VLDN((h) + 3, vf[((h) + 3) & 3]); \
      { const bf16x8 vb_ = (bf16x8){vf[(h) & 3][0][0], vf[(h) & 3][0][1], vf[(h) & 3][0][2], vf[(h) & 3][0][3], vf[(h) & 3][1][0], vf[(h) & 3][1][1], vf[(h) & 3][1][2], vf[(h) & 3][1][3]}; \
        const bf16x8 pa_ = ((h) >> 2) == 0 ? pa0 : ((h) >> 2) == 1 ? pa1 : pa2; \
        o[(h) & 3] = __builtin_amdgcn_mfma_f32_32x32x16_bf16(pa_, vb_, o[(h) & 3], 0, 0, 0); } } while (0)
#define FIN1(PC1) do { EXP16(PC1); float s_ = sum0; _Pragma("unroll") for (int r = 0; r < 16; ++r) s_ += PC1[r]; \
    auto rr_ = __builtin_amdgcn_permlane32_swap(__float_as_uint(s_), __float_as_uint(s_), false, false); l_reg += __uint_as_float(rr_[0]) + __uint_as_float(rr_[1]); \
    { unsigned a0_ = cvtpk(PC1[0], PC1[1]), a1_ = cvtpk(PC1[2], PC1[3]), b0_ = cvtpk(PC1[4], PC1[5]), b1_ = cvtpk(PC1[6], PC1[7]); PSWAP(a0_, a1_, b0_, b1_, pa2); } \
    { unsigned a0_ = cvtpk(PC1[8], PC1[9]), a1_ = cvtpk(PC1[10], PC1[11]), b0_ = cvtpk(PC1[12], PC1[13]), b1_ = cvtpk(PC1[14], PC1[15]); PSWAP(a0_, a1_, b0_, b1_, pa3); } } while (0)
#define STEP(PC0, PC1, PN0, PN1, j) do { \
    if ((j) + 2 < NT) WAIT_BAR4(); else WAIT_BAR0(); if ((j) + 3 < NT) DMA_T((j) + 3, s3); \
    const bool aC_ = ((j) >= t_lo) && ((j) < t_lo + 8), aN_ = ((j) + 1 < NT) && ((j) + 1 >= t_lo) && ((j) + 1 < t_lo + 8); \
    const int vso = s0 * SHM_V; \
    if (aC_) {     \
      const int kso = s1 * SHM_KN; bf16x8 kf[5]; s16x4 vf[4][2]; unsigned ca0, ca1, cb0, cb1; float sumA = sum0; \
      SBAR(); KLDN(0, kf[0]); KLDN(1, kf[1]); KLDN(2, kf[2]); KLDN(3, kf[3]); SBAR(); \
      _Pragma("unroll") for (int g = 0; g < 16; ++g) { const int d = g >> 1; \
        if (g + 4 < 16) KLDN(g + 4, kf[(g + 4) % 5]); \
        if (g == 13) { VLDN(0, vf[0]); } if (g == 14) { VLDN(1, vf[1]); } if (g == 15) { VLDN(2, vf[2]); } \
        if ((g & 1) == 0) PN0 = __builtin_amdgcn_mfma_f32_32x32x16_bf16(kf[g % 5], qr[d], (d == 0) ? negm : PN0, 0, 0, 0); \
        else              PN1 = __builtin_amdgcn_mfma_f32_32x32x16_bf16(kf[g % 5], qr[d], (d == 0) ? negm : PN1, 0, 0, 0); \
        if (g < 4) { PC1[2 * g] = __builtin_amdgcn_exp2f(PC1[2 * g]); PC1[2 * g + 1] = __builtin_amdgcn_exp2f(PC1[2 * g + 1]); if (g >= 1) { sumA += PC1[2 * g - 2]; sumA += PC1[2 * g - 1]; } PIN(PC1); PIN(sumA); } \
        if (g == 4) { sumA += PC1[6]; sumA += PC1[7]; PIN(sumA); } \
        if (g == 5) { ca0 = cvtpk(PC1[0], PC1[1]); ca1 = cvtpk(PC1[2], PC1[3]); } \
        if (g == 6) { cb0 = cvtpk(PC1[4], PC1[5]); cb1 = cvtpk(PC1[6], PC1[7]); } \
        if (g == 7) { PSWAP(ca0, ca1, cb0, cb1, pa2); PIN(pa2); } \
        if (g == 8) { auto rr_ = __builtin_amdgcn_permlane32_swap(__float_as_uint(sumA), __float_as_uint(sumA), false, false); \
                      l_reg += __uint_as_float(rr_[0]) + __uint_as_float(rr_[1]); PIN(l_reg); } \
        SBAR(); } \
      sum0 = 0.f; SBAR(); \
      _Pragma("unroll") for (int h = 0; h < 12; ++h) { \
        PV_GAP(h); \
        if (h >= 4 && h < 12) { PN0[2 * h - 8] = __builtin_amdgcn_exp2f(PN0[2 * h - 8]); PN0[2 * h - 7] = __builtin_amdgcn_exp2f(PN0[2 * h - 7]); if (h >= 5) { sum0 += PN0[2 * h - 10]; sum0 += PN0[2 * h - 9]; } PIN(PN0); PIN(sum0); } \
        if (h == 8) { ca0 = cvtpk(PN0[0], PN0[1]); ca1 = cvtpk(PN0[2], PN0[3]); } \
        if (h == 9) { cb0 = cvtpk(PN0[4], PN0[5]); cb1 = cvtpk(PN0[6], PN0[7]); } \
        if (h == 10) { PSWAP(ca0, ca1, cb0, cb1, pa0); PIN(pa0); } \
        SBAR(); \
        if (h == 3) { MASKB(PN0, PN1, (j) + 1, aN_); NEWMAX(PN0, PN1, false); SBAR(); } } \
      sum0 += PN0[14]; sum0 += PN0[15]; \
      ca0 = cvtpk(PN0[8], PN0[9]); ca1 = cvtpk(PN0[10], PN0[11]); cb0 = cvtpk(PN0[12], PN0[13]); cb1 = cvtpk(PN0[14], PN0[15]); PSWAP(ca0, ca1, cb0, cb1, pa1); \
      RESC(); \
    } else if (aN_) { \
      QK_PLAIN(PN0, PN1, s1 * SHM_KN); MASKB(PN0, PN1, (j) + 1, true); NEWMAX(PN0, PN1, true); EXP16(PN0); HALF0(PN0); \
    } \
    s0 = (s0 + 1) & 3; s1 = (s1 + 1) & 3; s3 = (s3 + 1) & 3; } while (0)
  int s0 = 0, s1 = 1, s3 = 3;
  WAIT_BAR4();
  if (t_lo == 0) { QK_PLAIN(pA0, pA1, 0); MASKB(pA0, pA1, 0, true); NEWMAX(pA0, pA1, true); EXP16(pA0); HALF0(pA0); }
  int j = 0;
  for (; j + 1 < NT; j += 2) { STEP(pA0, pA1, pB0, pB1, j); STEP(pB0, pB1, pA0, pA1, j + 1); }
  if (j < NT) { STEP(pA0, pA1, pB0, pB1, j); }
  if (hi == 0) li_l[r32] = l_reg; asm volatile("s_waitcnt lgkmcnt(0)" ::: "memory");
  float rli[16];
#pragma unroll
  for (int r = 0; r < 16; ++r) rli[r] = __builtin_amdgcn_rcpf(li_l[crow(r, hi)]);
  { unsigned zr[16][4];
#pragma unroll
    for (int r = 0; r < 16; ++r) { const long trow = wid * QBLK + crow(r, hi);
#pragma unroll
      for (int d0 = 0; d0 < 4; ++d0) zr[r][d0] = Zp[trow * LDZ + d0 * 32 + r32]; }
    asm volatile("s_waitcnt vmcnt(0)" ::: "memory"); SBAR();
#pragma unroll
    for (int r = 0; r < 16; ++r) { const long trow = wid * QBLK + crow(r, hi);
#pragma unroll
      for (int d0 = 0; d0 < 4; ++d0) { const float z = bf2f(zr[r][d0]); const float v = o[d0][r] * rli[r];
        const float g = v * z * __builtin_amdgcn_rcpf(1.f + __expf(-z));
        Op[((size_t)(d0 >> 1) * M_TOK + trow) * 64 + (d0 & 1) * 32 + r32] = (bf16_t)f2bf(g); } } }
  asm volatile("s_waitcnt vmcnt(0) lgkmcnt(0)\n\ts_barrier" ::: "memory");
#undef DMA_T
#undef MX3
#undef WAIT_BAR0
#undef WAIT_BAR4
#undef NEWMAX
#undef RESC
#undef EXP16
#undef PIN
#undef KLDN
#undef VLDN
#undef PSWAP
#undef HALF0
#undef MASKB
#undef QK_PLAIN
#undef PV_GAP
#undef FIN1
#undef STEP
}
#undef SBAR
}

__device__ __forceinline__ void wt_item(const float* __restrict__ W, int ldw, int K, int src_c0, bf16_t* __restrict__ WT, int dst_r0, int k0, LAS float* scr, int lane, int Ndst) {
#pragma unroll 32
    for (int i = 0; i < 32; ++i) { const int kk = 2 * i + (lane >> 5); scr[kk * 33 + (lane & 31)] = (src_c0 >= 0) ? W[(size_t)(k0 + kk) * ldw + src_c0 + (lane & 31)] : 0.f; }
    LDS_WAIT(); asm volatile("" ::: "memory");
    const int c = lane & 7;
#pragma unroll
    for (int j = 0; j < 4; ++j) { const int n = (lane >> 3) + 8 * j; const LAS float* s = scr + (8 * c) * 33 + n;
        v4u o; o.x = pk2(s[0 * 33], s[1 * 33]); o.y = pk2(s[2 * 33], s[3 * 33]); o.z = pk2(s[4 * 33], s[5 * 33]); o.w = pk2(s[6 * 33], s[7 * 33]);
        *(v4u*)(WT + ((size_t)(k0 >> 6) * Ndst + dst_r0 + n) * 64 + 8 * c) = o; }
    LDS_WAIT(); asm volatile("" ::: "memory");
}
__device__ __forceinline__ void conv_plain(const float* W, int K, int N, bf16_t* WT, LAS float* scr, int gw, int NGW, int lane) {
    const int nblk = N / 32, items = (K / 64) * nblk;
    for (int it = gw; it < items; it += NGW) { const int kb = it / nblk, nb = it % nblk; wt_item(W, N, K, nb * 32, WT, nb * 32, kb * 64, scr, lane, N); }
}
__device__ __forceinline__ void conv_mla_win(const float* W, bf16_t* WT, LAS float* scr, int gw, int NGW, int lane) {
    constexpr int nblk = MLA_NP / 32, items = (DM / 64) * nblk;
    for (int it = gw; it < items; it += NGW) { const int kb = it / nblk, nb = it % nblk;
        const int src = nb < 32 ? nb * 32 : nb < 96 ? 1088 + (nb - 32) * 32 : nb < 98 ? 1024 + (nb - 96) * 32 : -1;
        wt_item(W, 3136, DM, src, WT, nb * 32, kb * 64, scr, lane, MLA_NP); }
}
__device__ __forceinline__ void conv_generic(const float* W, int ldw, int K, int Ndst, bool win_map, bf16_t* WT, LAS float* scr, int gw, int NGW, int lane) {
    const int nblk = Ndst / 32, items = (K / 64) * nblk;
    for (int it = gw; it < items; it += NGW) { const int kb = it / nblk, nb = it % nblk; int src = nb * 32;
        if (win_map) src = nb < 32 ? nb * 32 : nb < 96 ? 1088 + (nb - 32) * 32 : nb < 98 ? 1024 + (nb - 96) * 32 : -1;
        wt_item(W, ldw, K, src, WT, nb * 32, kb * 64, scr, lane, Ndst); }
}
__device__ const double INV_FREQ[32] = {1.0, 0.7498942093324559, 0.5623413251903491, 0.4216965034285822, 0.31622776601683794, 0.23713737056616552, 0.1778279410038923, 0.1333521432163324,
    0.1, 0.07498942093324558, 0.05623413251903491, 0.042169650342858224, 0.03162277660168379, 0.023713737056616554, 0.01778279410038923, 0.01333521432163324,
    0.01, 0.007498942093324558, 0.005623413251903491, 0.004216965034285823, 0.0031622776601683794, 0.0023713737056616554, 0.0017782794100389228, 0.001333521432163324,
    0.001, 0.0007498942093324559, 0.0005623413251903491, 0.00042169650342858224, 0.00031622776601683794, 0.00023713737056616554, 0.00017782794100389227, 0.0001333521432163324};
__device__ __forceinline__ void rope_entry(int idx, float* cs, float* sn) {
    const int pos = idx >> 5, i = idx & 31;
    const double ang = (double)pos * INV_FREQ[i];
    const double k = __builtin_rint(ang * 0.15915494309189535);
    const double r = (ang - k * 6.283185307179586) - k * 2.4492935982947064e-16;
    const double r2 = r * r;
    double s = 1.0 / 51090942171709440000.0, c = 1.0 / 2432902008176640000.0;
    s = s * r2 - 1.0 / 121645100408832000.0;  c = c * r2 - 1.0 / 6402373705728000.0;
    s = s * r2 + 1.0 / 355687428096000.0;     c = c * r2 + 1.0 / 20922789888000.0;
    s = s * r2 - 1.0 / 1307674368000.0;       c = c * r2 - 1.0 / 87178291200.0;
    s = s * r2 + 1.0 / 6227020800.0;          c = c * r2 + 1.0 / 479001600.0;
    s = s * r2 - 1.0 / 39916800.0;            c = c * r2 - 1.0 / 3628800.0;
    s = s * r2 + 1.0 / 362880.0;              c = c * r2 + 1.0 / 40320.0;
    s = s * r2 - 1.0 / 5040.0;                c = c * r2 - 1.0 / 720.0;
    s = s * r2 + 1.0 / 120.0;                 c = c * r2 + 1.0 / 24.0;
    s = s * r2 - 1.0 / 6.0;                   c = c * r2 - 0.5;
    s = s * r2 + 1.0;                         c = c * r2 + 1.0;
    s = s * r;
    cs[idx] = (float)c; sn[idx] = (float)s;
}
constexpr int RPW = 2;
template <int MODE>
__device__ __forceinline__ void row_pass(const float* __restrict__ xin, float* __restrict__ xres, const bf16_t* __restrict__ y, const float* __restrict__ gpost,
                                         const float* __restrict__ gpre, bf16_t* __restrict__ h, int gw, int NGW, int lane) {
    for (int m = RPW * gw; m < M_TOK; m += RPW * NGW) {
        f32x4 xv[RPW][8]; v2u yy[RPW][8];
#pragma unroll
        for (int rr = 0; rr < RPW; ++rr) {
            const float* xr = ((MODE == 0 || xin != nullptr) ? xin : xres) + (size_t)(m + rr) * DM + lane * 4;
#pragma unroll
            for (int k = 0; k < 8; ++k) xv[rr][k] = *(const f32x4*)(xr + k * 256);
            if (MODE >= 1) { const bf16_t* yr = y + (size_t)(m + rr) * 256 + lane * 4;
#pragma unroll
                for (int k = 0; k < 8; ++k) yy[rr][k] = *(const v2u*)(yr + (size_t)k * ((size_t)M_TOK * 256)); }
        }
        if (MODE >= 1) {
            float rstd[RPW];
#pragma unroll
            for (int rr = 0; rr < RPW; ++rr) { float s = 0.f;
#pragma unroll
                for (int k = 0; k < 8; ++k)
#pragma unroll
                    for (int e = 0; e < 2; ++e) { const float a = bf2f(yy[rr][k][e] & 0xffffu), b = bf2f(yy[rr][k][e] >> 16); s += a * a + b * b; }
                rstd[rr] = 1.0f / sqrtf(wave_sum(s) * (1.f / DM) + RMS_EPS); }
#pragma unroll
            for (int k = 0; k < 8; ++k) { const f32x4 g = *(const f32x4*)(gpost + k * 256 + lane * 4);
#pragma unroll
                for (int rr = 0; rr < RPW; ++rr) { f32x4 yv;
                    yv[0] = bf2f(yy[rr][k][0] & 0xffffu); yv[1] = bf2f(yy[rr][k][0] >> 16); yv[2] = bf2f(yy[rr][k][1] & 0xffffu); yv[3] = bf2f(yy[rr][k][1] >> 16);
                    xv[rr][k] += yv * rstd[rr] * g; } }
        }
        if (MODE != 0)
#pragma unroll
        for (int rr = 0; rr < RPW; ++rr) { float* xo = xres + (size_t)(m + rr) * DM + lane * 4;
#pragma unroll
            for (int k = 0; k < 8; ++k) *(f32x4*)(xo + k * 256) = xv[rr][k]; }
        if (MODE <= 1) {
            float rstd[RPW];
#pragma unroll
            for (int rr = 0; rr < RPW; ++rr) { float s = 0.f;
#pragma unroll
                for (int k = 0; k < 8; ++k) s += (xv[rr][k][0] * xv[rr][k][0] + xv[rr][k][1] * xv[rr][k][1]) + (xv[rr][k][2] * xv[rr][k][2] + xv[rr][k][3] * xv[rr][k][3]);
                rstd[rr] = 1.0f / sqrtf(wave_sum(s) * (1.f / DM) + RMS_EPS); }
#pragma unroll
            for (int k = 0; k < 8; ++k) { const f32x4 g = *(const f32x4*)(gpre + k * 256 + lane * 4);
#pragma unroll
                for (int rr = 0; rr < RPW; ++rr) { const f32x4 a = xv[rr][k] * rstd[rr] * g;
                    v2u o; o.x = pk2(a[0], a[1]); o.y = pk2(a[2], a[3]);
                    *(v2u*)(h + ((size_t)(k * 4 + (lane >> 4)) * M_TOK + (m + rr)) * 64 + (lane & 15) * 4) = o; } }
        }
    }
}
__device__ __forceinline__ void mla_mid(const bf16_t* __restrict__ wino, const float* __restrict__ gq, const float* __restrict__ gkv, const float* __restrict__ cs_tab, const float* __restrict__ sn_tab,
                                        bf16_t* __restrict__ cqn, bf16_t* __restrict__ ckvn, bf16_t* __restrict__ kr, int gw, int NGW, int lane) {
    const f32x4 gq0 = *(const f32x4*)(gq + lane * 8), gq1 = *(const f32x4*)(gq + lane * 8 + 4), gk0 = *(const f32x4*)(gkv + lane * 8), gk1 = *(const f32x4*)(gkv + lane * 8 + 4);
    for (int m0 = 4 * gw; m0 < M_TOK; m0 += 4 * NGW) {
        v4u v[4][2]; unsigned w[4]; float cc[4], ss[4];
#pragma unroll
        for (int rr = 0; rr < 4; ++rr) { const bf16_t* row = wino + (size_t)(m0 + rr) * 256; constexpr size_t TS = (size_t)M_TOK * 256;
            v[rr][0] = *(const v4u*)(row + (size_t)(lane >> 5) * TS + (lane & 31) * 8); v[rr][1] = *(const v4u*)(row + (size_t)(2 + (lane >> 5)) * TS + (lane & 31) * 8);
            w[rr] = *(const unsigned*)(row + 12 * TS + 2 * (lane & 31));
            const int pos = (m0 + rr) & (SEQ - 1); cc[rr] = cs_tab[pos * 32 + (lane & 31)]; ss[rr] = sn_tab[pos * 32 + (lane & 31)]; }
#pragma unroll
        for (int rr = 0; rr < 4; ++rr) { const int m = m0 + rr;
#pragma unroll
            for (int part = 0; part < 2; ++part) {
                float f[8]; float s = 0.f;
#pragma unroll
                for (int e = 0; e < 4; ++e) { f[2 * e] = bf2f(v[rr][part][e] & 0xffffu); f[2 * e + 1] = bf2f(v[rr][part][e] >> 16); s += f[2 * e] * f[2 * e] + f[2 * e + 1] * f[2 * e + 1]; }
                const float rstd = 1.0f / sqrtf(wave_sum(s) * (1.f / LORA) + RMS_EPS);
                const f32x4 g0 = part == 0 ? gq0 : gk0, g1 = part == 0 ? gq1 : gk1;
                v4u o; o.x = pk2(f[0] * rstd * g0[0], f[1] * rstd * g0[1]); o.y = pk2(f[2] * rstd * g0[2], f[3] * rstd * g0[3]);
                o.z = pk2(f[4] * rstd * g1[0], f[5] * rstd * g1[1]); o.w = pk2(f[6] * rstd * g1[2], f[7] * rstd * g1[3]);
                *(v4u*)((part == 0 ? cqn : ckvn) + ((size_t)(lane >> 3) * M_TOK + m) * 64 + (lane & 7) * 8) = o;
            }
            if (lane < 32) { const float x1 = bf2f(w[rr] & 0xffffu), x2 = bf2f(w[rr] >> 16);
                *(unsigned*)(kr + (size_t)m * 64 + 2 * lane) = pk2(x1 * cc[rr] - x2 * ss[rr], x1 * ss[rr] + x2 * cc[rr]); }
        }
    }
}

typedef __attribute__((address_space(1))) unsigned gu32;
#define XB_TMO      128
#define XB_XCNT(j)  (256  + 64 * (j))
#define XB_XSUB(j)  (1280 + 64 * (j))
#define XB_XGEN(j)  (2304 + 64 * (j))
#define XB_TOP      3328
#define XB_TOPGEN   3392
#define XCD_BAR_WORDS 3456
#define XB_SPIN_CAP (1u << 18)

__device__ __forceinline__ unsigned xb_ld(unsigned* p)              { return __hip_atomic_load(p, __ATOMIC_RELAXED, __HIP_MEMORY_SCOPE_AGENT); }
__device__ __forceinline__ unsigned xb_add(unsigned* p, unsigned v) { return __hip_atomic_fetch_add(p, v, __ATOMIC_RELAXED, __HIP_MEMORY_SCOPE_AGENT); }
__device__ __forceinline__ unsigned xb_xcc_id() { return (unsigned)__builtin_amdgcn_s_getreg((3 << 11) | 20) & 0xFu; }
#define XB_SPIN(cond, bar) do { unsigned _sp = 0; while (cond) { __builtin_amdgcn_s_sleep(1); \
    if ((++_sp & 255u) == 0u) { if (xb_ld(&(bar)[XB_TMO])) break; if (_sp > XB_SPIN_CAP) { atomicAdd(&(bar)[XB_TMO], 1u); break; } } } } while (0)

struct XcdBarrier {
    unsigned* bar; unsigned x;
    volatile LAS unsigned* st;
};

__device__ __forceinline__ XcdBarrier xcd_barrier_post(unsigned* bar, volatile LAS unsigned* st) {
    XcdBarrier b; b.bar = bar; b.x = xb_xcc_id(); b.st = st;
    if (threadIdx.x == 0) (void)xb_add(&bar[XB_XCNT(b.x)], 1u);
    return b;
}
__device__ __forceinline__ void xcd_barrier_complete(unsigned* bar, unsigned x, unsigned& nloc, unsigned& nx) {
    const unsigned G = gridDim.x * gridDim.y * gridDim.z;
    unsigned sum, cnt, mine, sp = 0u;
    for (;;) {
        sum = 0u; cnt = 0u; mine = 0u;
#pragma unroll
        for (unsigned j = 0; j < 16; ++j) { const unsigned c = xb_ld(&bar[XB_XCNT(j)]); sum += c; cnt += (c > 0u) ? 1u : 0u; mine = (j == x) ? c : mine; }
        if (sum == G) break;
        __builtin_amdgcn_s_sleep(1);
        if ((++sp & 255u) == 0u) { if (xb_ld(&bar[XB_TMO])) break; if (sp > XB_SPIN_CAP) { atomicAdd(&bar[XB_TMO], 1u); break; } }
    }
    nloc = mine > 0u ? mine : 1u; nx = cnt > 0u ? cnt : 1u;
}

__device__ __forceinline__ void xcd_barrier(const XcdBarrier& b) {
    asm volatile("s_waitcnt vmcnt(0)" ::: "memory");
    __syncthreads();
    if (threadIdx.x == 0) {
        unsigned* bar = b.bar;
        __builtin_amdgcn_s_waitcnt(0);
        unsigned nloc = b.st[0], nx = b.st[1];
        if (nloc == 0u) { xcd_barrier_complete(bar, b.x, nloc, nx); b.st[0] = nloc; b.st[1] = nx; }
        const unsigned old = xb_add(&bar[XB_XSUB(b.x)], 1u);
        const unsigned gen = old / nloc;
        if (old + 1u == (gen + 1u) * nloc) {
            __builtin_amdgcn_fence(__ATOMIC_RELEASE, "agent");
            asm volatile("s_waitcnt vmcnt(0)" ::: "memory");
            const unsigned og = xb_add(&bar[XB_TOP], 1u);
            const unsigned tg = og / nx;
            if (og + 1u == (tg + 1u) * nx) xb_add(&bar[XB_TOPGEN], 1u);
            else XB_SPIN(xb_ld(&bar[XB_TOPGEN]) == tg, bar);
            __builtin_amdgcn_fence(__ATOMIC_ACQUIRE, "agent");
            xb_add(&bar[XB_XGEN(b.x)], 1u);
            asm volatile("s_waitcnt vmcnt(0)" ::: "memory");
        } else {
            XB_SPIN(xb_ld(&bar[XB_XGEN(b.x)]) == gen, bar);
            __builtin_amdgcn_fence(__ATOMIC_ACQUIRE, "agent");
            asm volatile("s_waitcnt vmcnt(0)" ::: "memory");
        }
    }
    __syncthreads();
}

__device__ const unsigned char PH_KIND[21]  = {0, 1, 2, 1, 4,  1, 5, 1, 3, 1, 4,  1, 2, 1, 4,  1, 5, 1, 3, 1, 4};
__device__ const unsigned char PH_LAYER[21] = {0, 0, 0, 0, 0,  1, 1, 1, 1, 1, 1,  2, 2, 2, 2,  3, 3, 3, 3, 3, 3};
__device__ const unsigned char PH_SUB[21]   = {0, 0, 1, 2, 3,  0, 1, 2, 3, 4, 5,  0, 1, 2, 3,  0, 1, 2, 3, 4, 5};
constexpr int LDS_BYTES = 147456;
constexpr int NPHASES = 21;
struct Args { const float* in[12]; float* out; unsigned char* ws; int ph_lo, ph_hi; };
static_assert(sizeof(Args) == 12 * 8 + 8 + 8 + 8, "no padding");

__global__ void __launch_bounds__(NWAVES * 64, 2) fwd_mega(Args args) {
    extern __shared__ __attribute__((aligned(16))) unsigned char lds[];
    cg::grid_group grid = cg::this_grid();
    XcdBarrier bar; bar.bar = (unsigned*)args.ws; bar.x = 0; bar.st = nullptr;
    if (args.ph_hi - args.ph_lo > 2) {
        volatile LAS unsigned* MISC = (volatile LAS unsigned*)((LAS unsigned char*)lds + LDS_BYTES - 128);
        if (threadIdx.x < 32) MISC[threadIdx.x] = 0u;
        __syncthreads();
        bar = xcd_barrier_post((unsigned*)args.ws, MISC + 8);
    }
    const int G = gridDim.x, bx = blockIdx.x;
    const int vcu = (G % 8 == 0) ? (bx % 8) * (G / 8) + bx / 8 : bx;
    const int NGW = G * NWAVES;
    if (EN_PRO && args.ph_lo == 0) {
        const int tid = opaque_tid(), lane = tid & 63, wave = __builtin_amdgcn_readfirstlane(tid >> 6), gw = vcu * NWAVES + wave;
        LAS float* scr = (LAS float*)((LAS unsigned char*)lds + wave * 16384);
        unsigned char* ws = args.ws;
        const float* x_in = args.in[0]; const float* norm_pre = args.in[1];
        const float* na_w_in = args.in[3]; const float* na_w_out = args.in[5];
        const float* mla_w_in = args.in[6]; const float* mla_w_q_b = args.in[8]; const float* mla_w_kv_b = args.in[10]; const float* mla_w_out = args.in[11];
        float* xres = args.out;
        float* cs_tab = (float*)(ws + WS_COS); float* sn_tab = (float*)(ws + WS_SIN);
        bf16_t* A_WIN = (bf16_t*)(ws + WS_A_WIN); bf16_t* A_WOUT = (bf16_t*)(ws + WS_A_WOUT);
        bf16_t* B_WIN = (bf16_t*)(ws + WS_B_WIN); bf16_t* B_WIN2 = (bf16_t*)(ws + WS_B_WIN2); bf16_t* B_WQB = (bf16_t*)(ws + WS_B_WQB); bf16_t* B_WKVB = (bf16_t*)(ws + WS_B_WKVB); bf16_t* B_WOUT = (bf16_t*)(ws + WS_B_WOUT);
        bf16_t* H = (bf16_t*)(ws + WS_H);
        for (int rc_ = 0; rc_ < REP_CONV; ++rc_) {
        conv_plain(na_w_in, DM, NA_N, A_WIN, scr, gw, NGW, lane);
        conv_plain(na_w_out, DM, DM, A_WOUT, scr, gw, NGW, lane);
        conv_mla_win(mla_w_in, B_WIN, scr, gw, NGW, lane);
        conv_plain(mla_w_q_b, LORA, QB_N, B_WQB, scr, gw, NGW, lane);
        conv_plain(mla_w_kv_b, LORA, KVB_N, B_WKVB, scr, gw, NGW, lane);
        conv_plain(mla_w_out, DM, DM, B_WOUT, scr, gw, NGW, lane);
        }
        for (int i = gw * 64 + lane; i < SEQ * 32; i += NGW * 64) rope_entry(i, cs_tab, sn_tab);
        row_pass<0>(x_in, xres, nullptr, nullptr, norm_pre, H, gw, NGW, lane);
    }
    for (int ph = args.ph_lo; ph < args.ph_hi; ++ph) {
        if (ph > args.ph_lo) { for (int rs_ = 0; rs_ < REP_SYNC; ++rs_) { if (ph == args.ph_lo + 1) grid.sync(); else xcd_barrier(bar); } }
        const int tid = opaque_tid(), lane = tid & 63, wave = __builtin_amdgcn_readfirstlane(tid >> 6), gw = vcu * NWAVES + wave;
        LAS float* scr = (LAS float*)((LAS unsigned char*)lds + wave * 16384);
        int zz = 0; asm volatile("" : "+s"(zz));
        unsigned char* ws = args.ws + zz;
        const float* x_in = args.in[0 + zz]; const float* norm_pre = args.in[1 + zz]; const float* norm_post = args.in[2 + zz];
        const float* na_w_in = args.in[3 + zz]; const float* na_rpb = args.in[4 + zz]; const float* na_w_out = args.in[5 + zz];
        const float* mla_w_in = args.in[6 + zz]; const float* mla_q_norm = args.in[7 + zz]; const float* mla_w_q_b = args.in[8 + zz];
        const float* mla_kv_norm = args.in[9 + zz]; const float* mla_w_kv_b = args.in[10 + zz]; const float* mla_w_out = args.in[11 + zz];
        float* xres = args.out + zz;
        float* cs_tab = (float*)(ws + WS_COS); float* sn_tab = (float*)(ws + WS_SIN);
        bf16_t* A_WIN = (bf16_t*)(ws + WS_A_WIN); bf16_t* A_WOUT = (bf16_t*)(ws + WS_A_WOUT);
        bf16_t* B_WIN = (bf16_t*)(ws + WS_B_WIN); bf16_t* B_WIN2 = (bf16_t*)(ws + WS_B_WIN2); bf16_t* B_WQB = (bf16_t*)(ws + WS_B_WQB); bf16_t* B_WKVB = (bf16_t*)(ws + WS_B_WKVB); bf16_t* B_WOUT = (bf16_t*)(ws + WS_B_WOUT);
        bf16_t* H = (bf16_t*)(ws + WS_H); bf16_t* QKVZ = (bf16_t*)(ws + WS_QKVZ); bf16_t* WINO = (bf16_t*)(ws + WS_WINO);
        bf16_t* QB = (bf16_t*)(ws + WS_Q); bf16_t* KVB = (bf16_t*)(ws + WS_KV); bf16_t* CQN = (bf16_t*)(ws + WS_CQN); bf16_t* CKVN = (bf16_t*)(ws + WS_CKVN);
        bf16_t* KR = (bf16_t*)(ws + WS_KR); bf16_t* Y = (bf16_t*)(ws + WS_Y);

        const int kind = PH_KIND[ph], layer = PH_LAYER[ph], sub = PH_SUB[ph];
        const int jl = layer >> 1; const bool is_mla = layer & 1;
        int conv_set = -1, cgw = gw, cNGW = NGW;

        if (kind == 0) {
        } else if (EN_GEMM && kind == 1) {
            const int ng = (is_mla && sub == 2) ? 2 : 1;
            for (int gi = 0; gi < ng * REP_GEMM; ++gi) {
                const bf16_t* A; const bf16_t* Bt; bf16_t* O; int N, K;
                if (!is_mla) { if (sub == 0) { A = H; Bt = A_WIN; O = QKVZ; N = NA_N; K = DM; } else { A = H; Bt = A_WOUT; O = Y; N = DM; K = DM; } }
                else { if (sub == 0) { A = H; Bt = (layer == 3) ? B_WIN2 : B_WIN; O = WINO; N = MLA_NP; K = DM; }
                       else if (sub == 2) { if ((gi % ng) == 0) { A = CQN; Bt = B_WQB; O = QB; N = QB_N; K = LORA; } else { A = CKVN; Bt = B_WKVB; O = KVB; N = KVB_N; K = LORA; } }
                       else { A = H; Bt = B_WOUT; O = Y; N = DM; K = DM; } }
                pg8::Gemm g{A, Bt, M_TOK, N, K}; pg8::StaticOrder S; S.init(M_TOK, N, G, bx);
                const bool tm_ = !(is_mla && sub == 2 && (gi % ng) == 0);
                pg8::EpiBf16<0> E{O, tm_ ? 256 : N, nullptr, tm_ ? 256 : 0, tm_ ? (size_t)M_TOK * 256 : (size_t)0, 1.f};
                pg8::gemm_phase<pg8::EpiBf16<0>, pg8::StaticOrder, true, true>((LAS unsigned char*)lds, g, S, E);
                if (is_mla && sub == 0) {
                    if (G != 256) conv_set = (layer == 1) ? 0 : 2;
                    else if (bx >= 64) { conv_set = (layer == 1) ? 0 : 2; cgw = (bx - 64) * NWAVES + wave; cNGW = (G - 64) * NWAVES; }
                }
            }
        } else if (EN_NA && kind == 2) {
            for (int rep = 0; rep < REP_NA; ++rep) for (int u = vcu; u < 1024; u += G) {
                const int bh = u >> 5, rg = u & 31, b = bh >> 4, h = bh & 15, r0row = rg * 4;
                const int R0 = min(max(r0row - 4, 0), 120), last = min(max(r0row - 1, 0), 120) + 7, NT = last - R0 + 1;
                const size_t tok0 = (size_t)b * SEQ + r0row * 64, key0 = (size_t)b * SEQ + R0 * 64;
                const size_t TS = (size_t)M_TOK * 256; const bf16_t* hb = QKVZ + (size_t)(h >> 1) * TS + (h & 1) * 128;
                att::na_unit3((char*)lds, hb + tok0 * 256, hb + 8 * TS + key0 * 256, hb + 16 * TS + key0 * 256,
                             hb + 24 * TS + tok0 * 256, H + ((size_t)(2 * h) * M_TOK + tok0) * 64, NT, R0, r0row, na_rpb + (size_t)(jl * 16 + h) * 465);
            }
        } else if (EN_MLA && kind == 3) {
            for (int rep = 0; rep < REP_MLA; ++rep) for (int u = vcu; u < 1024; u += G) {
                const int bh = u >> 5, qb = u & 31, b = bh >> 4, h = bh & 15;
                const size_t tok0 = (size_t)b * SEQ + qb * 256, key0 = (size_t)b * SEQ;
                const int un = (u + G < 1024) ? u + G : u, bhn = un >> 5; const size_t keyn = (size_t)(bhn >> 4) * SEQ; const int hn = bhn & 15;
                const size_t TS = (size_t)M_TOK * 256;
                att::mla_unit((char*)lds, QB + tok0 * QB_N + h * 192, KVB + h * TS + key0 * 256, KVB + h * TS + key0 * 256 + 128, KR + key0 * 64,
                              WINO + (size_t)(4 + (h >> 1)) * TS + tok0 * 256 + (h & 1) * 128, H + ((size_t)(2 * h) * M_TOK + tok0) * 64, SEQ / 64, cs_tab, sn_tab, qb * 256,
                              KVB + hn * TS + keyn * 256, KVB + hn * TS + keyn * 256 + 128, KR + keyn * 64, u == vcu, u + G < 1024);
            }
        } else if (EN_ROW && kind == 4) {
            const float* gpost = norm_post + layer * DM;
            if (layer == DEPTH - 1) row_pass<2>(nullptr, xres, Y, gpost, nullptr, nullptr, gw, NGW, lane);
            else {
                row_pass<1>(layer == 0 ? x_in : nullptr, xres, Y, gpost, norm_pre + (layer + 1) * DM, H, gw, NGW, lane);
            }
        } else if (EN_MID) {
            for (int rm_ = 0; rm_ < REP_MID; ++rm_) mla_mid(WINO, mla_q_norm + jl * LORA, mla_kv_norm + jl * LORA, cs_tab, sn_tab, CQN, CKVN, KR, gw, NGW, lane);
        }
        if (conv_set >= 0) {
            const int nmat = 3;
            for (int mi = 0; mi < nmat; ++mi) {
                const float* W; bf16_t* WT; int ldw, K, Nd; bool wm = false;
                if (conv_set == 0) { if (mi == 0) { W = na_w_in + (size_t)DM * NA_N; WT = A_WIN; ldw = NA_N; K = DM; Nd = NA_N; } else if (mi == 1) { W = na_w_out + (size_t)DM * DM; WT = A_WOUT; ldw = DM; K = DM; Nd = DM; }
                                     else { W = mla_w_in + (size_t)DM * 3136; WT = B_WIN2; ldw = 3136; K = DM; Nd = MLA_NP; wm = true; } }
                else { if (mi == 0) { W = mla_w_q_b + (size_t)LORA * QB_N; WT = B_WQB; ldw = QB_N; K = LORA; Nd = QB_N; }
                       else if (mi == 1) { W = mla_w_kv_b + (size_t)LORA * KVB_N; WT = B_WKVB; ldw = KVB_N; K = LORA; Nd = KVB_N; }
                       else { W = mla_w_out + (size_t)DM * DM; WT = B_WOUT; ldw = DM; K = DM; Nd = DM; } }
                conv_generic(W, ldw, K, Nd, wm, WT, scr, cgw, cNGW, lane);
            }
        }
    }
}

#ifndef MK_PER_PHASE
#define MK_PER_PHASE 0
#endif
extern "C" void kernel_launch(void* const* d_in, const int* in_sizes, int n_in, void* d_out, int out_size, void* d_ws, size_t ws_size, hipStream_t stream) {
    static int grid = 0;
    if (grid == 0) {
        if (n_in != 12 || in_sizes[0] != M_TOK * DM || out_size != M_TOK * DM || ws_size < WS_END) {
            fprintf(stderr, "kernel_launch: unexpected shapes: n_in %d in0 %d out %d ws %zu (need %zu)\n", n_in, n_in > 0 ? in_sizes[0] : -1, out_size, ws_size, (size_t)WS_END); grid = -1; return; }
        int dev = 0, cus = 0, per_cu = 0;
        hipGetDevice(&dev); hipDeviceGetAttribute(&cus, hipDeviceAttributeMultiprocessorCount, dev);
        if (hipFuncSetAttribute((const void*)fwd_mega, hipFuncAttributeMaxDynamicSharedMemorySize, LDS_BYTES) != hipSuccess) { fprintf(stderr, "kernel_launch: hipFuncSetAttribute failed\n"); grid = -1; return; }
        if (hipOccupancyMaxActiveBlocksPerMultiprocessor(&per_cu, (const void*)fwd_mega, NWAVES * 64, LDS_BYTES) != hipSuccess || per_cu < 1) { fprintf(stderr, "kernel_launch: occupancy query says %d\n", per_cu); per_cu = 1; }
        (void)hipGetLastError();
        grid = cus * per_cu;
    }
    if (grid < 0) return;
    if (hipMemsetAsync(d_ws, 0, 16384, stream) != hipSuccess) { fprintf(stderr, "kernel_launch: memset failed\n"); return; }
    Args a{};
    for (int i = 0; i < 12; ++i) a.in[i] = (const float*)d_in[i];
    a.out = (float*)d_out; a.ws = (unsigned char*)d_ws;
#if MK_PER_PHASE
    for (int ph = 0; ph < NPHASES; ++ph) {
        a.ph_lo = ph; a.ph_hi = ph + 1; void* kargs[] = {&a};
        hipError_t e = hipLaunchCooperativeKernel((const void*)fwd_mega, dim3(grid), dim3(NWAVES * 64), kargs, LDS_BYTES, stream);
        if (e != hipSuccess) { fprintf(stderr, "kernel_launch: cooperative launch (phase %d) failed: %s (grid %d)\n", ph, hipGetErrorString(e), grid); break; }
    }
#else
    a.ph_lo = 0; a.ph_hi = NPHASES; void* kargs[] = {&a};
    hipError_t e = hipLaunchCooperativeKernel((const void*)fwd_mega, dim3(grid), dim3(NWAVES * 64), kargs, LDS_BYTES, stream);
    if (e != hipSuccess) fprintf(stderr, "kernel_launch: cooperative launch failed: %s (grid %d)\n", hipGetErrorString(e), grid);
#endif
}
```

Baseline: 5.437 ms.

## Store GEMM A operands row-major and retile MLA query projection output

```diff
diff --git a/kernel.hip b/kernel.hip
--- a/kernel.hip
+++ b/kernel.hip
@@ -75,11 +75,10 @@
     unsigned voffA[2], voffB[2];
 #pragma unroll
     for (int i = 0; i < 2; ++i) { int R, C; stage_rc(tid * 16 + i * 8192, R, C); const int Rb = Epi::PERM ? ((R & ~31) + perm32(R & 31)) : R;
-        voffA[i] = (unsigned)(R * BK + C) * 2u; voffB[i] = (unsigned)(Rb * BK + C) * 2u; }
+        voffA[i] = (unsigned)(R * K + C) * 2u; voffB[i] = (unsigned)(Rb * BK + C) * 2u; }
     const size_t kstep = (size_t)(BK * 2);
     const size_t hstep = (size_t)HALF * K * 2;
     const size_t tstep = 2 * hstep;
-    const size_t kstepA = (size_t)g.M * BK * 2;
     const size_t kstepB = (size_t)g.N * BK * 2, hstepB = (size_t)HALF * BK * 2, tstepB = 2 * hstepB;
     const unsigned ldsw = (unsigned)wid * 1024u;
     const int aoff = lds_byte(wr * 64 + fr, fq * 8), boff = lds_byte(wc * 32 + fr, fq * 8);
@@ -107,41 +106,41 @@
 #pragma unroll
                 for (int n = 0; n < 2; ++n) acc[a][b][m][n] = (f32x4){0.f, 0.f, 0.f, 0.f};
     bf16x8 At[4][2], B0[2][2], B1[2][2];
-    const char* cA = (const char*)g.A + (size_t)cur.pm * tstepB; const char* cB = (const char*)g.Bt + (size_t)cur.pn * tstepB;
+    const char* cA = (const char*)g.A + (size_t)cur.pm * tstep; const char* cB = (const char*)g.Bt + (size_t)cur.pn * tstepB;
     S.a_ready(cur);
     if constexpr (SP2) {
-        PG8_STAGE(PG8_SB(0, 0), cB, voffB); PG8_STAGE(PG8_SB(0, 1), cB + hstepB, voffB); PG8_STAGE(PG8_SA(0, 0), cA, voffA); PG8_STAGE(PG8_SA(0, 1), cA + hstepB, voffA);
+        PG8_STAGE(PG8_SB(0, 0), cB, voffB); PG8_STAGE(PG8_SB(0, 1), cB + hstepB, voffB); PG8_STAGE(PG8_SA(0, 0), cA, voffA); PG8_STAGE(PG8_SA(0, 1), cA + hstep, voffA);
         if (wr == 1) PG8_BAR;
         PG8_WAIT_V(2); PG8_BAR;
-        PG8_STAGE(PG8_SB(1, 0), cB + kstepB, voffB); PG8_STAGE(PG8_SA(1, 0), cA + kstepA, voffA); PG8_STAGE(PG8_SB(1, 1), cB + hstepB + kstepB, voffB);
+        PG8_STAGE(PG8_SB(1, 0), cB + kstepB, voffB); PG8_STAGE(PG8_SA(1, 0), cA + kstep, voffA); PG8_STAGE(PG8_SB(1, 1), cB + hstepB + kstepB, voffB);
         PG8_WAIT_V(6); PG8_BAR;
     } else {
-        PG8_STAGE(PG8_SB(0, 0), cB, voffB); PG8_STAGE(PG8_SA(0, 0), cA, voffA); PG8_STAGE(PG8_SB(0, 1), cB + hstepB, voffB); PG8_STAGE(PG8_SA(0, 1), cA + hstepB, voffA);
+        PG8_STAGE(PG8_SB(0, 0), cB, voffB); PG8_STAGE(PG8_SA(0, 0), cA, voffA); PG8_STAGE(PG8_SB(0, 1), cB + hstepB, voffB); PG8_STAGE(PG8_SA(0, 1), cA + hstep, voffA);
         if (wr == 1) PG8_BAR;
         PG8_WAIT_V(4); PG8_BAR;
-        PG8_STAGE(PG8_SB(1, 0), cB + kstepB, voffB); PG8_STAGE(PG8_SA(1, 0), cA + kstepA, voffA); PG8_STAGE(PG8_SB(1, 1), cB + hstepB + kstepB, voffB);
+        PG8_STAGE(PG8_SB(1, 0), cB + kstepB, voffB); PG8_STAGE(PG8_SA(1, 0), cA + kstep, voffA); PG8_STAGE(PG8_SB(1, 1), cB + hstepB + kstepB, voffB);
         PG8_WAIT_V(6); PG8_BAR;
     }
     for (;;) {
         const bool has_next = S.next(ui + 1, nxt);
-        const char* nA = has_next ? (const char*)g.A + (size_t)nxt.pm * tstepB : cA; const char* nB = has_next ? (const char*)g.Bt + (size_t)nxt.pn * tstepB : cB;
+        const char* nA = has_next ? (const char*)g.A + (size_t)nxt.pm * tstep : cA; const char* nB = has_next ? (const char*)g.Bt + (size_t)nxt.pn * tstepB : cB;
         for (int t = 0; t < nt; t += 2) {
             const bool last = (t == nt - 2);
-            const char* a1 = cA + (size_t)(t + 1) * kstepA;
-            const char* a2 = last ? nA : cA + (size_t)(t + 2) * kstepA; const char* b2 = last ? nB : cB + (size_t)(t + 2) * kstepB;
-            const char* a3 = a2 + kstepA; const char* b3 = b2 + kstepB;
+            const char* a1 = cA + (size_t)(t + 1) * kstep;
+            const char* a2 = last ? nA : cA + (size_t)(t + 2) * kstep; const char* b2 = last ? nB : cB + (size_t)(t + 2) * kstepB;
+            const char* a3 = a2 + kstep; const char* b3 = b2 + kstepB;
             if (last && has_next) S.a_ready(nxt);
             if constexpr (SP2) {
-            PG8_LDB(B0, 0, 0); PG8_LDB(B1, 0, 1); PG8_SCHED; PG8_LDA(At, 0, 0); PG8_STAGE(PG8_SA(1, 1), a1 + hstepB, voffA);
+            PG8_LDB(B0, 0, 0); PG8_LDB(B1, 0, 1); PG8_SCHED; PG8_LDA(At, 0, 0); PG8_STAGE(PG8_SA(1, 1), a1 + hstep, voffA);
             PG8_WAIT_V(8); PG8_WAIT_L(0); PG8_BAR; PG8_MMA(0, 0, At, B0); PG8_MMA(0, 1, At, B1); PG8_BAR; PG8_SCHED;
             PG8_LDA(At, 0, 1); PG8_STAGE(PG8_SB(0, 0), b2, voffB); PG8_STAGE(PG8_SB(0, 1), b2 + hstepB, voffB); PG8_STAGE(PG8_SA(0, 0), a2, voffA);
             PG8_WAIT_V(8); PG8_WAIT_L(0); PG8_BAR; PG8_MMA(1, 0, At, B0); PG8_MMA(1, 1, At, B1); PG8_BAR; PG8_SCHED;
-            PG8_LDB(B0, 1, 0); PG8_LDB(B1, 1, 1); PG8_SCHED; PG8_LDA(At, 1, 0); PG8_STAGE(PG8_SA(0, 1), a2 + hstepB, voffA);
+            PG8_LDB(B0, 1, 0); PG8_LDB(B1, 1, 1); PG8_SCHED; PG8_LDA(At, 1, 0); PG8_STAGE(PG8_SA(0, 1), a2 + hstep, voffA);
             PG8_WAIT_V(8); PG8_WAIT_L(0); PG8_BAR; PG8_MMA(0, 0, At, B0); PG8_MMA(0, 1, At, B1); PG8_BAR; PG8_SCHED;
             PG8_LDA(At, 1, 1); PG8_STAGE(PG8_SB(1, 0), b3, voffB); PG8_STAGE(PG8_SB(1, 1), b3 + hstepB, voffB); PG8_STAGE(PG8_SA(1, 0), a3, voffA);
             PG8_WAIT_V(8); PG8_WAIT_L(0); PG8_BAR; PG8_MMA(1, 0, At, B0); PG8_MMA(1, 1, At, B1); PG8_BAR; PG8_SCHED;
             } else {
-            PG8_LDB(B0, 0, 0); PG8_SCHED; PG8_LDA(At, 0, 0); PG8_STAGE(PG8_SA(1, 1), a1 + hstepB, voffA);
+            PG8_LDB(B0, 0, 0); PG8_SCHED; PG8_LDA(At, 0, 0); PG8_STAGE(PG8_SA(1, 1), a1 + hstep, voffA);
             PG8_WAIT_L(8); PG8_BAR; PG8_WAIT_L(0); PG8_MMA(0, 0, At, B0); PG8_BAR; PG8_SCHED;
             PG8_LDB(B1, 0, 1); PG8_STAGE(PG8_SB(0, 0), b2, voffB);
             PG8_BAR; PG8_WAIT_L(0); PG8_MMA(0, 1, At, B1); PG8_BAR;
@@ -149,7 +148,7 @@
             PG8_BAR; PG8_WAIT_L(0); PG8_MMA(1, 0, At, B0); PG8_BAR; PG8_SCHED;
             PG8_STAGE(PG8_SB(0, 1), b2 + hstepB, voffB);
             PG8_WAIT_V(6); PG8_BAR; PG8_MMA(1, 1, At, B1); PG8_BAR;
-            PG8_LDB(B0, 1, 0); PG8_SCHED; PG8_LDA(At, 1, 0); PG8_STAGE(PG8_SA(0, 1), a2 + hstepB, voffA);
+            PG8_LDB(B0, 1, 0); PG8_SCHED; PG8_LDA(At, 1, 0); PG8_STAGE(PG8_SA(0, 1), a2 + hstep, voffA);
             PG8_WAIT_L(8); PG8_BAR; PG8_WAIT_L(0); PG8_MMA(0, 0, At, B0); PG8_BAR; PG8_SCHED;
             PG8_LDB(B1, 1, 1); PG8_STAGE(PG8_SB(1, 0), b3, voffB);
             PG8_BAR; PG8_WAIT_L(0); PG8_MMA(0, 1, At, B1); PG8_BAR;
@@ -437,7 +436,7 @@
 #pragma unroll
       for (int d0 = 0; d0 < 4; ++d0) { const float z = bf2f(zr[r][d0]); const float v = o[d0][r] * rli[r];
         const float g = v * z * __builtin_amdgcn_rcpf(1.f + __expf(-z));
-        Op[((size_t)(d0 >> 1) * M_TOK + trow) * 64 + (d0 & 1) * 32 + r32] = (bf16_t)f2bf(g); } } }
+        Op[trow * DM + d0 * 32 + r32] = (bf16_t)f2bf(g); } } }
   __syncthreads();
 #undef SLOAD
 #undef SWRITE
@@ -512,9 +511,9 @@
 }
 __device__ __forceinline__ void mla_unit(char* lds, const bf16_t* __restrict__ Qp, const bf16_t* __restrict__ Knp, const bf16_t* __restrict__ Vp,
                                          const bf16_t* __restrict__ Krp, const bf16_t* __restrict__ Zp, bf16_t* __restrict__ Op, const int NT,
-                                         const float* __restrict__ cs_tab, const float* __restrict__ sn_tab, const int pos0,
+                                         const float* __restrict__ cs_tab, const float* __restrict__ sn_tab, const int pos0, const bf16_t* __restrict__ Qrp,
                                          const bf16_t* nKnp, const bf16_t* nVp, const bf16_t* nKrp, const bool first, const bool has_next) {
-  constexpr int LDQ = QB_N, LDK = 256, LDZ = 256;
+  constexpr int LDQ = 256, LDK = 256, LDZ = 256;
   constexpr float SCALE = 0.07216878364870322f;
   constexpr float C = SCALE * 1.4426950408889634f, THRS = THR / SCALE;
   const int tid = opaque_tid(), wid = __builtin_amdgcn_readfirstlane(tid >> 6), lane = tid & 63, r32 = lane & 31, hi = lane >> 5;
@@ -547,7 +546,7 @@
   { const int pos = pos0 + wid * QBLK + r32;
 #pragma unroll
     for (int d0 = 0; d0 < 4; ++d0) {
-      const u32x4 raw = *reinterpret_cast<const u32x4*>(Qw + 128 + d0 * 16);
+      const u32x4 raw = *reinterpret_cast<const u32x4*>(Qrp + (long)(wid * QBLK + r32) * LDQ + hi * 8 + d0 * 16);
       const int i0 = d0 * 8 + hi * 4;
       const f32x4 cc = *reinterpret_cast<const f32x4*>(cs_tab + pos * 32 + i0) * C, ss = *reinterpret_cast<const f32x4*>(sn_tab + pos * 32 + i0) * C;
       u32x4 w;
@@ -660,7 +659,7 @@
 #pragma unroll
       for (int d0 = 0; d0 < 4; ++d0) { const float z = bf2f(zr[r][d0]); const float v = o[d0][r] * rli[r];
         const float g = v * z * __builtin_amdgcn_rcpf(1.f + __expf(-z));
-        Op[((size_t)(d0 >> 1) * M_TOK + trow) * 64 + (d0 & 1) * 32 + r32] = (bf16_t)f2bf(g); } } }
+        Op[trow * DM + d0 * 32 + r32] = (bf16_t)f2bf(g); } } }
   asm volatile("s_waitcnt vmcnt(0) lgkmcnt(0)\n\ts_barrier" ::: "memory");
 #undef DMA_K
 #undef DMA_V
@@ -757,7 +756,7 @@
 #pragma unroll
       for (int d0 = 0; d0 < 4; ++d0) { const float z = bf2f(zr[r][d0]); const float v = o[d0][r] * rli[r];
         const float g = v * z * __builtin_amdgcn_rcpf(1.f + __expf(-z));
-        Op[((size_t)(d0 >> 1) * M_TOK + trow) * 64 + (d0 & 1) * 32 + r32] = (bf16_t)f2bf(g); } } }
+        Op[trow * DM + d0 * 32 + r32] = (bf16_t)f2bf(g); } } }
   asm volatile("s_waitcnt vmcnt(0) lgkmcnt(0)\n\ts_barrier" ::: "memory");
 #undef DMA_T
 }
@@ -896,7 +895,7 @@
 #pragma unroll
       for (int d0 = 0; d0 < 4; ++d0) { const float z = bf2f(zr[r][d0]); const float v = o[d0][r] * rli[r];
         const float g = v * z * __builtin_amdgcn_rcpf(1.f + __expf(-z));
-        Op[((size_t)(d0 >> 1) * M_TOK + trow) * 64 + (d0 & 1) * 32 + r32] = (bf16_t)f2bf(g); } } }
+        Op[trow * DM + d0 * 32 + r32] = (bf16_t)f2bf(g); } } }
   asm volatile("s_waitcnt vmcnt(0) lgkmcnt(0)\n\ts_barrier" ::: "memory");
 #undef DMA_T
 #undef MX3
@@ -940,10 +939,11 @@
         const int src = nb < 32 ? nb * 32 : nb < 96 ? 1088 + (nb - 32) * 32 : nb < 98 ? 1024 + (nb - 96) * 32 : -1;
         wt_item(W, 3136, DM, src, WT, nb * 32, kb * 64, scr, lane, MLA_NP); }
 }
-__device__ __forceinline__ void conv_generic(const float* W, int ldw, int K, int Ndst, bool win_map, bf16_t* WT, LAS float* scr, int gw, int NGW, int lane) {
+__device__ __forceinline__ void conv_generic(const float* W, int ldw, int K, int Ndst, int win_map, bf16_t* WT, LAS float* scr, int gw, int NGW, int lane) {
     const int nblk = Ndst / 32, items = (K / 64) * nblk;
     for (int it = gw; it < items; it += NGW) { const int kb = it / nblk, nb = it % nblk; int src = nb * 32;
-        if (win_map) src = nb < 32 ? nb * 32 : nb < 96 ? 1088 + (nb - 32) * 32 : nb < 98 ? 1024 + (nb - 96) * 32 : -1;
+        if (win_map == 1) src = nb < 32 ? nb * 32 : nb < 96 ? 1088 + (nb - 32) * 32 : nb < 98 ? 1024 + (nb - 96) * 32 : -1;
+        if (win_map == 2) { const int n0 = nb * 32; src = n0 < 2048 ? (n0 >> 7) * 192 + (n0 & 127) : ((n0 - 2048) >> 6) * 192 + 128 + ((n0 - 2048) & 63); }
         wt_item(W, ldw, K, src, WT, nb * 32, kb * 64, scr, lane, Ndst); }
 }
 __device__ const double INV_FREQ[32] = {1.0, 0.7498942093324559, 0.5623413251903491, 0.4216965034285822, 0.31622776601683794, 0.23713737056616552, 0.1778279410038923, 0.1333521432163324,
@@ -1018,7 +1018,7 @@
 #pragma unroll
                 for (int rr = 0; rr < RPW; ++rr) { const f32x4 a = xv[rr][k] * rstd[rr] * g;
                     v2u o; o.x = pk2(a[0], a[1]); o.y = pk2(a[2], a[3]);
-                    *(v2u*)(h + ((size_t)(k * 4 + (lane >> 4)) * M_TOK + (m + rr)) * 64 + (lane & 15) * 4) = o; } }
+                    *(v2u*)(h + (size_t)(m + rr) * DM + lane * 4 + k * 256) = o; } }
         }
     }
 }
@@ -1043,7 +1043,7 @@
                 const f32x4 g0 = part == 0 ? gq0 : gk0, g1 = part == 0 ? gq1 : gk1;
                 v4u o; o.x = pk2(f[0] * rstd * g0[0], f[1] * rstd * g0[1]); o.y = pk2(f[2] * rstd * g0[2], f[3] * rstd * g0[3]);
                 o.z = pk2(f[4] * rstd * g1[0], f[5] * rstd * g1[1]); o.w = pk2(f[6] * rstd * g1[2], f[7] * rstd * g1[3]);
-                *(v4u*)((part == 0 ? cqn : ckvn) + ((size_t)(lane >> 3) * M_TOK + m) * 64 + (lane & 7) * 8) = o;
+                *(v4u*)((part == 0 ? cqn : ckvn) + (size_t)m * LORA + lane * 8) = o;
             }
             if (lane < 32) { const float x1 = bf2f(w[rr] & 0xffffu), x2 = bf2f(w[rr] >> 16);
                 *(unsigned*)(kr + (size_t)m * 64 + 2 * lane) = pk2(x1 * cc[rr] - x2 * ss[rr], x1 * ss[rr] + x2 * cc[rr]); }
@@ -1157,7 +1157,7 @@
         conv_plain(na_w_in, DM, NA_N, A_WIN, scr, gw, NGW, lane);
         conv_plain(na_w_out, DM, DM, A_WOUT, scr, gw, NGW, lane);
         conv_mla_win(mla_w_in, B_WIN, scr, gw, NGW, lane);
-        conv_plain(mla_w_q_b, LORA, QB_N, B_WQB, scr, gw, NGW, lane);
+        conv_generic(mla_w_q_b, QB_N, LORA, QB_N, 2, B_WQB, scr, gw, NGW, lane);
         conv_plain(mla_w_kv_b, LORA, KVB_N, B_WKVB, scr, gw, NGW, lane);
         conv_plain(mla_w_out, DM, DM, B_WOUT, scr, gw, NGW, lane);
         }
@@ -1196,7 +1196,7 @@
                        else if (sub == 2) { if ((gi % ng) == 0) { A = CQN; Bt = B_WQB; O = QB; N = QB_N; K = LORA; } else { A = CKVN; Bt = B_WKVB; O = KVB; N = KVB_N; K = LORA; } }
                        else { A = H; Bt = B_WOUT; O = Y; N = DM; K = DM; } }
                 pg8::Gemm g{A, Bt, M_TOK, N, K}; pg8::StaticOrder S; S.init(M_TOK, N, G, bx);
-                const bool tm_ = !(is_mla && sub == 2 && (gi % ng) == 0);
+                const bool tm_ = true;
                 pg8::EpiBf16<0> E{O, tm_ ? 256 : N, nullptr, tm_ ? 256 : 0, tm_ ? (size_t)M_TOK * 256 : (size_t)0, 1.f};
                 pg8::gemm_phase<pg8::EpiBf16<0>, pg8::StaticOrder, true, true>((LAS unsigned char*)lds, g, S, E);
                 if (is_mla && sub == 0) {
@@ -1211,7 +1211,7 @@
                 const size_t tok0 = (size_t)b * SEQ + r0row * 64, key0 = (size_t)b * SEQ + R0 * 64;
                 const size_t TS = (size_t)M_TOK * 256; const bf16_t* hb = QKVZ + (size_t)(h >> 1) * TS + (h & 1) * 128;
                 att::na_unit3((char*)lds, hb + tok0 * 256, hb + 8 * TS + key0 * 256, hb + 16 * TS + key0 * 256,
-                             hb + 24 * TS + tok0 * 256, H + ((size_t)(2 * h) * M_TOK + tok0) * 64, NT, R0, r0row, na_rpb + (size_t)(jl * 16 + h) * 465);
+                             hb + 24 * TS + tok0 * 256, H + tok0 * DM + h * 128, NT, R0, r0row, na_rpb + (size_t)(jl * 16 + h) * 465);
             }
         } else if (EN_MLA && kind == 3) {
             for (int rep = 0; rep < REP_MLA; ++rep) for (int u = vcu; u < 1024; u += G) {
@@ -1219,8 +1219,8 @@
                 const size_t tok0 = (size_t)b * SEQ + qb * 256, key0 = (size_t)b * SEQ;
                 const int un = (u + G < 1024) ? u + G : u, bhn = un >> 5; const size_t keyn = (size_t)(bhn >> 4) * SEQ; const int hn = bhn & 15;
                 const size_t TS = (size_t)M_TOK * 256;
-                att::mla_unit((char*)lds, QB + tok0 * QB_N + h * 192, KVB + h * TS + key0 * 256, KVB + h * TS + key0 * 256 + 128, KR + key0 * 64,
-                              WINO + (size_t)(4 + (h >> 1)) * TS + tok0 * 256 + (h & 1) * 128, H + ((size_t)(2 * h) * M_TOK + tok0) * 64, SEQ / 64, cs_tab, sn_tab, qb * 256,
+                att::mla_unit((char*)lds, QB + (size_t)(h >> 1) * TS + tok0 * 256 + (h & 1) * 128, KVB + h * TS + key0 * 256, KVB + h * TS + key0 * 256 + 128, KR + key0 * 64,
+                              WINO + (size_t)(4 + (h >> 1)) * TS + tok0 * 256 + (h & 1) * 128, H + tok0 * DM + h * 128, SEQ / 64, cs_tab, sn_tab, qb * 256, QB + (size_t)(8 + (h >> 2)) * TS + tok0 * 256 + (h & 3) * 64,
                               KVB + hn * TS + keyn * 256, KVB + hn * TS + keyn * 256 + 128, KR + keyn * 64, u == vcu, u + G < 1024);
             }
         } else if (EN_ROW && kind == 4) {
@@ -1235,10 +1235,10 @@
         if (conv_set >= 0) {
             const int nmat = 3;
             for (int mi = 0; mi < nmat; ++mi) {
-                const float* W; bf16_t* WT; int ldw, K, Nd; bool wm = false;
+                const float* W; bf16_t* WT; int ldw, K, Nd; int wm = 0;
                 if (conv_set == 0) { if (mi == 0) { W = na_w_in + (size_t)DM * NA_N; WT = A_WIN; ldw = NA_N; K = DM; Nd = NA_N; } else if (mi == 1) { W = na_w_out + (size_t)DM * DM; WT = A_WOUT; ldw = DM; K = DM; Nd = DM; }
-                                     else { W = mla_w_in + (size_t)DM * 3136; WT = B_WIN2; ldw = 3136; K = DM; Nd = MLA_NP; wm = true; } }
-                else { if (mi == 0) { W = mla_w_q_b + (size_t)LORA * QB_N; WT = B_WQB; ldw = QB_N; K = LORA; Nd = QB_N; }
+                                     else { W = mla_w_in + (size_t)DM * 3136; WT = B_WIN2; ldw = 3136; K = DM; Nd = MLA_NP; wm = 1; } }
+                else { if (mi == 0) { W = mla_w_q_b + (size_t)LORA * QB_N; WT = B_WQB; ldw = QB_N; K = LORA; Nd = QB_N; wm = 2; }
                        else if (mi == 1) { W = mla_w_kv_b + (size_t)LORA * KVB_N; WT = B_WKVB; ldw = KVB_N; K = LORA; Nd = KVB_N; }
                        else { W = mla_w_out + (size_t)DM * DM; WT = B_WOUT; ldw = DM; K = DM; Nd = DM; } }
                 conv_generic(W, ldw, K, Nd, wm, WT, scr, cgw, cNGW, lane);
```

Measured after the change: 5.423 ms, median of 2. No clear change (-0.2%).
